# Kernel tuning notes

Hardware: AMD Instinct MI355X
Metric: run time of the kernel (lower is better)

## Reference

```python
"""Hybrid parallel-head-group backbone block (DEPTH layers) for a flow-matching generator over latent tokens.

Inputs:  x (BATCH, SEQ, D_MODEL) noisy latent tokens on a grid of width GRID_W (row = t // GRID_W, col = t % GRID_W);
         c (BATCH, D_MODEL) conditioning vector; ctx (BATCH, CTX_LEN, D_MODEL) un-noised context prefix tokens;
         c_ctx (D_MODEL,) learned modulation vector used for the context tokens; per-layer weights stacked on a
         leading DEPTH axis.
Output:  latent stream (BATCH, SEQ, D_MODEL) after the final RMSNorm.

Each layer: adaLN-modulated RMSNorm -> one combined input projection whose columns are partitioned among four
parallel head groups (bidirectional gated DeltaNet | windowed GQA with sink | chunked spatial-gating MLP |
bidirectional mLSTM) -> concatenation over head groups -> one output projection -> gated residual; then an
adaLN-modulated squared-ReLU MLP with gated residual. Context and latent tokens share all weights.
"""
import math
import jax
import jax.numpy as jnp
from jax import lax

D_MODEL = 1024
BATCH = 8
SEQ = 2048
DEPTH = 4

CTX_LEN = 256
GRID_W = 64
HEAD_DIM = 64
D_MIX = D_MODEL
GROUP_W = D_MIX // 4
N_GROUP_HEADS = GROUP_W // HEAD_DIM
N_DIR = 2
NORM_EPS = 1e-6
N_MOD = 6
GDN_HEADS = N_GROUP_HEADS
GDN_CONV = 5
GDN_CHUNK = 64
SWA_Q_HEADS = N_GROUP_HEADS
SWA_KV_HEADS = 2
SWA_WINDOW = 128
SWA_BLOCK = 128
ROPE_THETA = 10000.0
GMLP_GROUPS = N_GROUP_HEADS
GMLP_CHUNK = 128
MLSTM_HEADS = N_GROUP_HEADS
MLSTM_CHUNK = 64
D_FF = 4 * D_MODEL

IN_SPLITS = (GROUP_W, GROUP_W, GROUP_W, GROUP_W, N_DIR * GDN_HEADS, N_DIR * GDN_HEADS,
             GROUP_W, SWA_KV_HEADS * HEAD_DIM, SWA_KV_HEADS * HEAD_DIM,
             GROUP_W, GROUP_W,
             GROUP_W, GROUP_W, GROUP_W, GROUP_W, N_DIR * MLSTM_HEADS, N_DIR * MLSTM_HEADS)
D_IN = sum(IN_SPLITS)


def rmsnorm(x, w):
    xf = x.astype(jnp.float32)
    y = xf * lax.rsqrt(jnp.mean(xf * xf, axis=-1, keepdims=True) + NORM_EPS)
    return (y * w.astype(jnp.float32)).astype(x.dtype)


def l2norm(x):
    xf = x.astype(jnp.float32)
    return xf * lax.rsqrt(jnp.sum(xf * xf, axis=-1, keepdims=True) + NORM_EPS)


def heads(t, n):
    return t.reshape(t.shape[:-1] + (n, t.shape[-1] // n))


def split_cols(z):
    out, start = [], 0
    for size in IN_SPLITS:
        out.append(z[..., start:start + size])
        start += size
    return out


def modulate(h, shift, scale):
    return h * (1 + scale) + shift


def dwconv_centred(x, w):
    k, ch = w.shape
    return lax.conv_general_dilated(x, w[:, None, :].astype(x.dtype), window_strides=(1,),
                                    padding=[(k // 2, k // 2)], dimension_numbers=('NWC', 'WIO', 'NWC'),
                                    feature_group_count=ch)


def to_chunks(t, chunk):
    bsz, length, h = t.shape[:3]
    t = t.astype(jnp.float32).reshape((bsz, length // chunk, chunk, h) + t.shape[3:])
    return jnp.moveaxis(t, (1, 3), (0, 2))


def from_chunks(t):
    t = jnp.moveaxis(t, (0, 2), (1, 3))
    return t.reshape((t.shape[0], t.shape[1] * t.shape[2]) + t.shape[3:])


def gdn_scan(q, k, v, g, beta, state):
    '''Chunked gated delta rule. q,k (B,L,H,dk) l2-normalised, v (B,L,H,dv), g log-decay (B,L,H),
    beta (B,L,H), state (B,H,dk,dv): S_t = a_t (I - b_t k_t k_t^T) S_{t-1} + b_t k_t v_t^T, o_t = S_t^T q_t.'''
    dk, dv = q.shape[-1], v.shape[-1]
    q = to_chunks(q, GDN_CHUNK) * dk ** -0.5
    k = to_chunks(k, GDN_CHUNK)
    v = to_chunks(v, GDN_CHUNK)
    g = to_chunks(g, GDN_CHUNK)
    beta = to_chunks(beta, GDN_CHUNK)
    idx = jnp.arange(GDN_CHUNK)
    incl = idx[:, None] >= idx[None, :]
    strict = idx[:, None] > idx[None, :]
    gcum = jnp.cumsum(g, axis=-1)
    decay = jnp.exp(jnp.where(incl, gcum[..., :, None] - gcum[..., None, :], -jnp.inf))
    kbeta = k * beta[..., None]
    a = jnp.where(strict, jnp.einsum('nbhik,nbhjk->nbhij', kbeta, k) * decay, 0.0)
    rhs = jnp.concatenate([v * beta[..., None], kbeta * jnp.exp(gcum)[..., None]], axis=-1)
    sol = lax.linalg.triangular_solve(a + jnp.eye(GDN_CHUNK, dtype=jnp.float32), rhs,
                                      left_side=True, lower=True)
    u, w = sol[..., :dv], sol[..., dv:]
    attn = jnp.einsum('nbhik,nbhjk->nbhij', q, k) * decay
    q_dec = q * jnp.exp(gcum)[..., None]
    k_dec = k * jnp.exp(gcum[..., -1:] - gcum)[..., None]
    g_last = jnp.exp(gcum[..., -1])

    def step(s, inp):
        u_c, w_c, attn_c, q_c, k_c, gl_c = inp
        v_new = u_c - jnp.einsum('bhck,bhkv->bhcv', w_c, s)
        o = jnp.einsum('bhck,bhkv->bhcv', q_c, s) + jnp.einsum('bhij,bhjv->bhiv', attn_c, v_new)
        s = s * gl_c[..., None, None] + jnp.einsum('bhck,bhcv->bhkv', k_c, v_new)
        return s, o

    state, o = lax.scan(step, state, (u, w, attn, q_dec, k_dec, g_last))
    return from_chunks(o), state


def mlstm_scan(q, k, v, ig, fg, state):
    '''Chunkwise-parallel stabilised mLSTM. q,k (B,L,H,dk), v (B,L,H,dv), ig/fg gate pre-activations (B,L,H),
    state = (C (B,H,dk,dv), n (B,H,dk), m (B,H)); h_t = (C_t q_t) / max(|n_t.q_t|, 1) in stabilised units.'''
    dk = q.shape[-1]
    q = to_chunks(q, MLSTM_CHUNK) * dk ** -0.5
    k = to_chunks(k, MLSTM_CHUNK)
    v = to_chunks(v, MLSTM_CHUNK)
    ig = to_chunks(ig, MLSTM_CHUNK)
    logf = jax.nn.log_sigmoid(to_chunks(fg, MLSTM_CHUNK))
    idx = jnp.arange(MLSTM_CHUNK)
    incl = idx[:, None] >= idx[None, :]
    b = jnp.cumsum(logf, axis=-1)
    dmat = jnp.where(incl, b[..., :, None] - b[..., None, :] + ig[..., None, :], -jnp.inf)
    dmax = jnp.max(dmat, axis=-1)
    qk = jnp.einsum('nbhik,nbhjk->nbhij', q, k)
    b_last = b[..., -1]
    w_state = b[..., -1:] - b + ig
    w_state_max = jnp.max(w_state, axis=-1)

    def step(carry, inp):
        c_mem, n_vec, m = carry
        q_c, k_c, v_c, b_c, d_c, dmax_c, qk_c, ws_c, wsmax_c, bl_c = inp
        inter = b_c + m[..., None]
        m_t = jnp.maximum(inter, dmax_c)
        s = qk_c * jnp.exp(d_c - m_t[..., None])
        w_inter = jnp.exp(inter - m_t)
        num = (w_inter[..., None] * jnp.einsum('bhck,bhkv->bhcv', q_c, c_mem)
               + jnp.einsum('bhij,bhjv->bhiv', s, v_c))
        den = w_inter * jnp.einsum('bhck,bhk->bhc', q_c, n_vec) + jnp.sum(s, axis=-1)
        h = num / jnp.maximum(jnp.abs(den), jnp.exp(-m_t))[..., None]
        m_new = jnp.maximum(bl_c + m, wsmax_c)
        carry_decay = jnp.exp(bl_c + m - m_new)
        k_w = k_c * jnp.exp(ws_c - m_new[..., None])[..., None]
        c_mem = carry_decay[..., None, None] * c_mem + jnp.einsum('bhck,bhcv->bhkv', k_w, v_c)
        n_vec = carry_decay[..., None] * n_vec + jnp.sum(k_w, axis=-2)
        return (c_mem, n_vec, m_new), h

    state, h = lax.scan(step, state, (q, k, v, b, dmat, dmax, qk, w_state, w_state_max, b_last))
    return from_chunks(h), state


def bidirectional_prefixed(scan_fn, ctx_seq, ctx_gates, lat_seq, lat_gates, state0):
    '''Per direction: scan the context from state0, then scan the latent tokens from that direction's final
    context state. Gate tensors are (B, L, N_DIR, H); direction d uses slice d. Outputs summed over directions.'''
    out_x, out_c = 0.0, 0.0
    for d in range(N_DIR):
        flip = (lambda t: jnp.flip(t, axis=1)) if d == 1 else (lambda t: t)
        c_args = [flip(t) for t in ctx_seq] + [flip(gt[:, :, d]) for gt in ctx_gates]
        x_args = [flip(t) for t in lat_seq] + [flip(gt[:, :, d]) for gt in lat_gates]
        o_c, ctx_state = scan_fn(*c_args, state0)
        o_x, _ = scan_fn(*x_args, ctx_state)
        out_c = out_c + flip(o_c)
        out_x = out_x + flip(o_x)
    return out_x, out_c


def gdn_mixer(lat, cx, conv_w, a_log, dt_bias, norm_w):
    dtype = lat[0].dtype

    def branch(q, k, v, a, b):
        qkv = jax.nn.silu(dwconv_centred(jnp.concatenate([q, k, v], axis=-1), conv_w))
        q, k, v = jnp.split(qkv, 3, axis=-1)
        g = -jnp.exp(a_log.astype(jnp.float32)) * jax.nn.softplus(
            heads(a.astype(jnp.float32), N_DIR) + dt_bias.astype(jnp.float32))
        beta = jax.nn.sigmoid(heads(b.astype(jnp.float32), N_DIR))
        seq = (l2norm(heads(q, GDN_HEADS)), l2norm(heads(k, GDN_HEADS)), heads(v, GDN_HEADS))
        return seq, (g, beta)

    (sx, gx), (sc, gcx) = branch(*lat[:3], *lat[4:]), branch(*cx[:3], *cx[4:])
    state0 = jnp.zeros((lat[0].shape[0], GDN_HEADS, HEAD_DIM, HEAD_DIM), jnp.float32)
    ox, oc = bidirectional_prefixed(gdn_scan, sc, gcx, sx, gx, state0)

    def finish(o, z):
        o = rmsnorm(o, norm_w) * jax.nn.silu(heads(z.astype(jnp.float32), GDN_HEADS))
        return o.reshape(o.shape[:2] + (GROUP_W,)).astype(dtype)

    return finish(ox, lat[3]), finish(oc, cx[3])


def axial_rope(length, dtype):
    rows = length // GRID_W
    row = jnp.repeat(jnp.arange(rows), GRID_W).astype(jnp.float32)
    col = (jnp.arange(rows * GRID_W) % GRID_W).astype(jnp.float32)
    n_freq = HEAD_DIM // 4
    inv = jnp.power(ROPE_THETA, -jnp.arange(n_freq, dtype=jnp.float32) / n_freq)
    ang = jnp.concatenate([row[:, None] * inv, col[:, None] * inv], axis=-1)
    return jnp.cos(ang)[:, None, :].astype(dtype), jnp.sin(ang)[:, None, :].astype(dtype)


def apply_rope(t, cos, sin):
    half = t.shape[-1] // 2
    t1, t2 = t[..., :half], t[..., half:]
    return jnp.concatenate([t1 * cos - t2 * sin, t1 * sin + t2 * cos], axis=-1)


def sink_softmax(sink_logit, scores):
    sk = jnp.broadcast_to(sink_logit, scores.shape[:-1] + (1,))
    return jax.nn.softmax(jnp.concatenate([sk, scores], axis=-1), axis=-1)[..., 1:]


def banded_window_attention(q, k, v, kc, vc, sink):
    bsz, length, hq, dh = q.shape
    hkv = k.shape[2]
    grp = hq // hkv
    blk = SWA_BLOCK
    nb = length // blk
    scale = dh ** -0.5
    qb = q.reshape(bsz, nb, blk, hkv, grp, dh)

    def band(t):
        tp = jnp.pad(t, ((0, 0), (blk, blk), (0, 0), (0, 0))).reshape(bsz, nb + 2, blk, hkv, dh)
        return jnp.concatenate([tp[:, :-2], tp[:, 1:-1], tp[:, 2:]], axis=2)

    kb, vb = band(k), band(v)
    s_loc = jnp.einsum('bnqhgd,bnkhd->bnhgqk', qb, kb).astype(jnp.float32) * scale
    s_ctx = jnp.einsum('bnqhgd,bchd->bnhgqc', qb, kc).astype(jnp.float32) * scale
    qi = jnp.arange(blk)[:, None]
    kj = jnp.arange(3 * blk)[None, :]
    kpos = jnp.arange(nb)[:, None, None] * blk + kj[None] - blk
    mask = (jnp.abs(kj - blk - qi) <= SWA_WINDOW)[None] & (kpos >= 0) & (kpos < length)
    s_loc = jnp.where(mask[None, :, None, None], s_loc, -jnp.inf)
    sk = sink.astype(jnp.float32).reshape(hkv, grp)[None, None, :, :, None, None]
    p = sink_softmax(sk, jnp.concatenate([s_loc, s_ctx], axis=-1)).astype(v.dtype)
    p_loc, p_ctx = p[..., :3 * blk], p[..., 3 * blk:]
    o = (jnp.einsum('bnhgqk,bnkhd->bnqhgd', p_loc, vb)
         + jnp.einsum('bnhgqc,bchd->bnqhgd', p_ctx, vc))
    return o.reshape(bsz, length, hq * dh)


def context_attention(qc, kc, vc, sink):
    bsz, lc, hq, dh = qc.shape
    hkv = kc.shape[2]
    grp = hq // hkv
    q = qc.reshape(bsz, lc, hkv, grp, dh)
    s = jnp.einsum('bqhgd,bkhd->bhgqk', q, kc).astype(jnp.float32) * dh ** -0.5
    sk = sink.astype(jnp.float32).reshape(hkv, grp)[None, :, :, None, None]
    p = sink_softmax(sk, s).astype(vc.dtype)
    return jnp.einsum('bhgqk,bkhd->bqhgd', p, vc).reshape(bsz, lc, hq * dh)


def swa_mixer(lat, cx, sink):
    qx, kx, vx = lat
    qc, kc, vc = cx
    cos, sin = axial_rope(qx.shape[1], qx.dtype)
    qx = apply_rope(heads(qx, SWA_Q_HEADS), cos, sin)
    kx = apply_rope(heads(kx, SWA_KV_HEADS), cos, sin)
    kc, vc = heads(kc, SWA_KV_HEADS), heads(vc, SWA_KV_HEADS)
    o_x = banded_window_attention(qx, kx, heads(vx, SWA_KV_HEADS), kc, vc, sink)
    o_c = context_attention(heads(qc, SWA_Q_HEADS), kc, vc, sink)
    return o_x, o_c


def gmlp_mixer(u, v, w_s, b_s, norm_w):
    bsz, length, _ = u.shape
    n = length // GMLP_CHUNK
    u = jax.nn.gelu(u)
    v = rmsnorm(jax.nn.gelu(v), norm_w)
    vb = v.reshape(bsz, n, GMLP_CHUNK, GMLP_GROUPS, GROUP_W // GMLP_GROUPS)
    mixed = jnp.einsum('gpq,bnqgd->bnpgd', w_s, vb) + b_s.T[None, None, :, :, None]
    return u * mixed.reshape(bsz, length, GROUP_W)


def mlstm_mixer(lat, cx, ig_bias, fg_bias, norm_w):
    dtype = lat[0].dtype

    def branch(q, k, v, i, f):
        seq = (heads(q, MLSTM_HEADS), heads(k, MLSTM_HEADS), heads(v, MLSTM_HEADS))
        gates = (heads(i.astype(jnp.float32), N_DIR) + ig_bias.astype(jnp.float32),
                 heads(f.astype(jnp.float32), N_DIR) + fg_bias.astype(jnp.float32))
        return seq, gates

    (sx, gx), (sc, gcx) = branch(*lat[:3], *lat[4:]), branch(*cx[:3], *cx[4:])
    bsz = lat[0].shape[0]
    state0 = (jnp.zeros((bsz, MLSTM_HEADS, HEAD_DIM, HEAD_DIM), jnp.float32),
              jnp.zeros((bsz, MLSTM_HEADS, HEAD_DIM), jnp.float32),
              jnp.zeros((bsz, MLSTM_HEADS), jnp.float32))
    hx, hc = bidirectional_prefixed(mlstm_scan, sc, gcx, sx, gx, state0)

    def finish(h, o):
        h = rmsnorm(h, norm_w.reshape(MLSTM_HEADS, HEAD_DIM)).reshape(h.shape[:2] + (GROUP_W,))
        return (jax.nn.sigmoid(o.astype(jnp.float32)) * h).astype(dtype)

    return finish(hx, lat[3]), finish(hc, cx[3])


def token_mixing(hx, hc, w_in, gdn_conv_w, gdn_a_log, gdn_dt_bias, gdn_norm_w, swa_sink,
                 gmlp_w_s, gmlp_b_s, gmlp_norm_w, mlstm_ig_bias, mlstm_fg_bias, mlstm_norm_w):
    zx = split_cols(hx @ w_in)
    zc = split_cols(hc @ w_in)
    a_x, a_c = gdn_mixer(zx[0:6], zc[0:6], gdn_conv_w, gdn_a_log, gdn_dt_bias, gdn_norm_w)
    b_x, b_c = swa_mixer(zx[6:9], zc[6:9], swa_sink)
    c_x = gmlp_mixer(zx[9], zx[10], gmlp_w_s, gmlp_b_s, gmlp_norm_w)
    c_c = gmlp_mixer(zc[9], zc[10], gmlp_w_s, gmlp_b_s, gmlp_norm_w)
    d_x, d_c = mlstm_mixer(zx[11:17], zc[11:17], mlstm_ig_bias, mlstm_fg_bias, mlstm_norm_w)
    mix_x = jnp.concatenate([a_x, b_x, c_x, d_x], axis=-1)
    mix_c = jnp.concatenate([a_c, b_c, c_c, d_c], axis=-1)
    return mix_x, mix_c


def channel_mlp(h, w1, w2):
    return jnp.square(jax.nn.relu(h @ w1)) @ w2


def setup_inputs(seed: int = 0) -> dict:
    key = jax.random.key(seed)
    ks = iter(jax.random.split(key, 32))
    f32 = jnp.float32

    def nrm(shape, s):
        return jax.random.normal(next(ks), shape, f32) * s

    x = nrm((BATCH, SEQ, D_MODEL), 1.0)
    c = nrm((BATCH, D_MODEL), 1.0)
    ctx = nrm((BATCH, CTX_LEN, D_MODEL), 1.0)
    c_ctx = nrm((D_MODEL,), 1.0)
    ada_w = nrm((DEPTH, D_MODEL, N_MOD * D_MODEL), 0.5 * D_MODEL ** -0.5)
    ada_b = nrm((DEPTH, N_MOD * D_MODEL), 0.02)
    norm1_w = 1.0 + nrm((DEPTH, D_MODEL), 0.02)
    norm2_w = 1.0 + nrm((DEPTH, D_MODEL), 0.02)
    w_in = nrm((DEPTH, D_MODEL, D_IN), D_MODEL ** -0.5)
    w_out = nrm((DEPTH, D_MIX, D_MODEL), D_MIX ** -0.5)
    gdn_conv_w = nrm((DEPTH, GDN_CONV, 3 * GROUP_W), GDN_CONV ** -0.5)
    gdn_a_log = jnp.log(jax.random.uniform(next(ks), (DEPTH, N_DIR, GDN_HEADS), f32, 1.0, 16.0))
    dt = jnp.exp(jax.random.uniform(next(ks), (DEPTH, N_DIR, GDN_HEADS), f32,
                                    math.log(1e-3), math.log(1e-1)))
    gdn_dt_bias = dt + jnp.log(-jnp.expm1(-dt))
    gdn_norm_w = 1.0 + nrm((DEPTH, HEAD_DIM), 0.02)
    swa_sink = nrm((DEPTH, SWA_Q_HEADS), 1.0)
    gmlp_w_s = nrm((DEPTH, GMLP_GROUPS, GMLP_CHUNK, GMLP_CHUNK), GMLP_CHUNK ** -0.5)
    gmlp_b_s = 1.0 + nrm((DEPTH, GMLP_GROUPS, GMLP_CHUNK), 0.02)
    gmlp_norm_w = 1.0 + nrm((DEPTH, GROUP_W), 0.02)
    mlstm_ig_bias = nrm((DEPTH, N_DIR, MLSTM_HEADS), 0.1)
    mlstm_fg_bias = 3.0 + 3.0 * jax.random.uniform(next(ks), (DEPTH, N_DIR, MLSTM_HEADS), f32)
    mlstm_norm_w = 1.0 + nrm((DEPTH, GROUP_W), 0.02)
    mlp_w1 = nrm((DEPTH, D_MODEL, D_FF), D_MODEL ** -0.5)
    mlp_w2 = nrm((DEPTH, D_FF, D_MODEL), D_FF ** -0.5)
    final_norm_w = 1.0 + nrm((D_MODEL,), 0.02)
    return {'x': x, 'c': c, 'ctx': ctx, 'c_ctx': c_ctx, 'ada_w': ada_w, 'ada_b': ada_b,
            'norm1_w': norm1_w, 'norm2_w': norm2_w, 'w_in': w_in, 'w_out': w_out,
            'gdn_conv_w': gdn_conv_w, 'gdn_a_log': gdn_a_log, 'gdn_dt_bias': gdn_dt_bias,
            'gdn_norm_w': gdn_norm_w, 'swa_sink': swa_sink, 'gmlp_w_s': gmlp_w_s, 'gmlp_b_s': gmlp_b_s,
            'gmlp_norm_w': gmlp_norm_w, 'mlstm_ig_bias': mlstm_ig_bias, 'mlstm_fg_bias': mlstm_fg_bias,
            'mlstm_norm_w': mlstm_norm_w, 'mlp_w1': mlp_w1, 'mlp_w2': mlp_w2, 'final_norm_w': final_norm_w}


def reference(x, c, ctx, c_ctx, ada_w, ada_b, norm1_w, norm2_w, w_in, w_out, gdn_conv_w, gdn_a_log,
              gdn_dt_bias, gdn_norm_w, swa_sink, gmlp_w_s, gmlp_b_s, gmlp_norm_w, mlstm_ig_bias,
              mlstm_fg_bias, mlstm_norm_w, mlp_w1, mlp_w2, final_norm_w):
    for l in range(DEPTH):
        last = l == DEPTH - 1
        mod_x = jnp.split((jax.nn.silu(c) @ ada_w[l] + ada_b[l])[:, None, :], N_MOD, axis=-1)
        mod_c = jnp.split((jax.nn.silu(c_ctx) @ ada_w[l] + ada_b[l])[None, None, :], N_MOD, axis=-1)
        hx = modulate(rmsnorm(x, norm1_w[l]), mod_x[0], mod_x[1])
        hc = modulate(rmsnorm(ctx, norm1_w[l]), mod_c[0], mod_c[1])
        mix_x, mix_c = token_mixing(hx, hc, w_in[l], gdn_conv_w[l], gdn_a_log[l], gdn_dt_bias[l],
                                    gdn_norm_w[l], swa_sink[l], gmlp_w_s[l], gmlp_b_s[l], gmlp_norm_w[l],
                                    mlstm_ig_bias[l], mlstm_fg_bias[l], mlstm_norm_w[l])
        x = x + mod_x[2] * (mix_x @ w_out[l])
        x = x + mod_x[5] * channel_mlp(modulate(rmsnorm(x, norm2_w[l]), mod_x[3], mod_x[4]),
                                       mlp_w1[l], mlp_w2[l])
        if not last:
            ctx = ctx + mod_c[2] * (mix_c @ w_out[l])
            ctx = ctx + mod_c[5] * channel_mlp(modulate(rmsnorm(ctx, norm2_w[l]), mod_c[3], mod_c[4]),
                                               mlp_w1[l], mlp_w2[l])
    return rmsnorm(x, final_norm_w)
```

## Files before the change

kernel.hip:

```cpp
#include <hip/hip_runtime.h>
#include <cstdio>
#include <cstdint>
#ifndef MK_PER_PHASE
#define MK_PER_PHASE 0
#endif
#define PROBE_KIND -1
#define PROBE_SUB 0
namespace pg8 {
#define PG8_LAS __attribute__((address_space(3)))
typedef unsigned short bf16_t;
typedef short bf16x8 __attribute__((ext_vector_type(8)));
typedef float f32x4 __attribute__((ext_vector_type(4)));
typedef unsigned u32x4 __attribute__((ext_vector_type(4)));
constexpr int BM = 256, BK = 64, HALF = 128, HTB = HALF * BK * 2  , STAGE_BYTES = 8 * HTB, NXCD = 8, WGM = 8;

__host__ __device__ __forceinline__ int lds_byte(int r, int c) { const int st = (r >> 4) * 2 + (c >> 5), rr = r & 15, cc = c & 31, ob = rr * 64 + cc * 2; return st * 1024 + (ob ^ (((ob >> 9) & 1) << 5)); }
__host__ __device__ __forceinline__ void stage_rc(int b, int& R, int& C) { const int st = b / 1024, sb = b % 1024, swz = sb ^ (((sb >> 9) & 1) << 5); R = (st >> 1) * 16 + swz / 64; C = (st & 1) * 32 + (swz % 64) / 2; }
__host__ __device__ __forceinline__ int perm32(int rho) { const int n = rho >> 4, i = rho & 15; return 8 * (i >> 2) + 4 * n + (i & 3); }

struct Unit { int pm, pn; };
struct Gemm { const bf16_t* A; const bf16_t* Bt; int M, N, K; };

struct StaticOrder {
    int nM, nN, nwg, G, c;
    __host__ __device__ void init(int M, int N, int G_, int c_) { nM = M / BM; nN = N / BM; nwg = nM * nN; G = G_; c = c_; }
    __host__ __device__ bool next(int i, Unit& u) const {
        const long L = (long)i * G + c; if (L >= nwg) return false;
        int wgid = (int)L; { const int q = nwg / NXCD, r = nwg % NXCD, xcd = wgid % NXCD, off = wgid / NXCD; wgid = (xcd < r ? xcd * (q + 1) : r * (q + 1) + (xcd - r) * q) + off; }
        const int nig = WGM * nN, gid = wgid / nig, fm = gid * WGM, gsz = (nM - fm) < WGM ? (nM - fm) : WGM;
        u.pm = fm + ((wgid % nig) % gsz); u.pn = (wgid % nig) / gsz; return true;
    }
    __device__ __forceinline__ void a_ready(const Unit&) const {}
    __device__ __forceinline__ void done(const Unit&) const {}
};

__device__ __forceinline__ unsigned cvt_pk_bf16(float lo, float hi) { unsigned r; asm volatile("v_cvt_pk_bf16_f32 %0, %1, %2" : "=v"(r) : "v"(lo), "v"(hi)); return r; }

template <int ACT  > struct EpiBf16 {
    static constexpr bool PERM = true, AFTER_DRAIN = false;
    bf16_t* O; int ldc;
    __device__ __forceinline__ void operator()(const f32x4 (&acc)[2][2][4][2], const Unit& u, int wr, int wc, int fr, int fq) const {
        const int row0 = u.pm * BM + wr * 64 + fr; const int col0 = u.pn * BM + wc * 32 + 8 * fq;
#pragma unroll
        for (int ai = 0; ai < 2; ++ai)
#pragma unroll
            for (int m = 0; m < 4; ++m) { bf16_t* rowp = O + (size_t)(row0 + ai * HALF + m * 16) * ldc + col0;
#pragma unroll
                for (int bj = 0; bj < 2; ++bj) { f32x4 v0 = acc[ai][bj][m][0], v1 = acc[ai][bj][m][1];
                    if (ACT == 1) {
#pragma unroll
                        for (int e = 0; e < 4; ++e) { float a = fmaxf(v0[e], 0.f), b = fmaxf(v1[e], 0.f); v0[e] = a * a; v1[e] = b * b; } }
                    u32x4 w; w.x = cvt_pk_bf16(v0[0], v0[1]); w.y = cvt_pk_bf16(v0[2], v0[3]); w.z = cvt_pk_bf16(v1[0], v1[1]); w.w = cvt_pk_bf16(v1[2], v1[3]);
                    *(u32x4*)(rowp + bj * HALF) = w; } }
    }
};

struct EpiResid {
    static constexpr bool PERM = false, AFTER_DRAIN = false;
    float* xlat; float* xctx; const float* gmod;
    __device__ __forceinline__ void operator()(const f32x4 (&acc)[2][2][4][2], const Unit& u, int wr, int wc, int fr, int fq) const {
        const int bm = u.pm < 64 ? (u.pm >> 3) : 8;
        float* base = u.pm < 64 ? xlat + (size_t)u.pm * BM * 1024 : xctx + (size_t)(u.pm - 64) * BM * 1024;
        const float* g = gmod + bm * 6144;
        const int col0 = u.pn * BM + wc * 32 + 4 * fq;
        f32x4 gv[2][2];
#pragma unroll
        for (int bj = 0; bj < 2; ++bj)
#pragma unroll
            for (int n = 0; n < 2; ++n) gv[bj][n] = *(const f32x4*)(g + col0 + bj * HALF + n * 16);
#pragma unroll
        for (int ai = 0; ai < 2; ++ai)
#pragma unroll
            for (int m = 0; m < 4; ++m) { float* rowp = base + (size_t)(ai * HALF + wr * 64 + m * 16 + fr) * 1024 + col0;
                f32x4 xv[2][2];
#pragma unroll
                for (int bj = 0; bj < 2; ++bj)
#pragma unroll
                    for (int n = 0; n < 2; ++n) xv[bj][n] = *(const f32x4*)(rowp + bj * HALF + n * 16);
#pragma unroll
                for (int bj = 0; bj < 2; ++bj)
#pragma unroll
                    for (int n = 0; n < 2; ++n) *(f32x4*)(rowp + bj * HALF + n * 16) = xv[bj][n] + gv[bj][n] * acc[ai][bj][m][n];
                if (m & 1) asm volatile("" ::: "memory"); }
    }
};

template <class Epi, class Sched, bool ALIGN_EPI = false, bool SP2 = false>
__device__ __forceinline__ void gemm_phase(PG8_LAS unsigned char* lds, const Gemm g, const Sched& S, const Epi& E, int tid_in) {
    int tid_o = tid_in; asm volatile("" : "+v"(tid_o)); const int tid = tid_o, wid = __builtin_amdgcn_readfirstlane(tid >> 6), lane = tid & 63, wr = wid >> 2, wc = wid & 3, fr = lane & 15, fq = lane >> 4;
    const int K = g.K, nt = K / BK;
    unsigned voffA[2], voffB[2];
#pragma unroll
    for (int i = 0; i < 2; ++i) { int R, C; stage_rc(tid * 16 + i * 8192, R, C); const int Rb = Epi::PERM ? ((R & ~31) + perm32(R & 31)) : R;
        voffA[i] = (unsigned)(R * K + C) * 2u; voffB[i] = (unsigned)(Rb * K + C) * 2u; }
    const size_t kstep = (size_t)(BK * 2);
    const size_t hstep = (size_t)HALF * K * 2;
    const size_t tstep = 2 * hstep;
    const unsigned ldsw = (unsigned)wid * 1024u;
    const int aoff = lds_byte(wr * 64 + fr, fq * 8), boff = lds_byte(wc * 32 + fr, fq * 8);
#define PG8_SA(b, h) (((b) * 2 + (h)) * HTB)
#define PG8_SB(b, h) ((4 + (b) * 2 + (h)) * HTB)
#define PG8_STAGE(bufoff, gbase, voff) do { _Pragma("unroll") for (int _i = 0; _i < 2; ++_i) \
        __builtin_amdgcn_global_load_lds((const unsigned*)((const char*)(gbase) + (voff)[_i]), (PG8_LAS unsigned*)(lds + (bufoff) + ldsw + _i * 8192), 16, 0, 0); } while (0)
#define PG8_LDA(dst, b, h) do { _Pragma("unroll") for (int m = 0; m < 4; ++m) _Pragma("unroll") for (int k = 0; k < 2; ++k) dst[m][k] = *(const PG8_LAS bf16x8*)(lds + PG8_SA(b, h) + aoff + m * 2048 + k * 1024); } while (0)
#define PG8_LDB(dst, b, h) do { _Pragma("unroll") for (int n = 0; n < 2; ++n) _Pragma("unroll") for (int k = 0; k < 2; ++k) dst[n][k] = *(const PG8_LAS bf16x8*)(lds + PG8_SB(b, h) + boff + n * 2048 + k * 1024); } while (0)
#define PG8_MMA(ai, bj, At, Bt) do { __builtin_amdgcn_s_setprio(1); _Pragma("unroll") for (int m = 0; m < 4; ++m) _Pragma("unroll") for (int n = 0; n < 2; ++n) _Pragma("unroll") for (int k = 0; k < 2; ++k) \
        acc[ai][bj][m][n] = __builtin_amdgcn_mfma_f32_16x16x32_bf16(Bt[n][k], At[m][k], acc[ai][bj][m][n], 0, 0, 0); __builtin_amdgcn_s_setprio(0); } while (0)
#define PG8_WAIT_V(n) asm volatile("s_waitcnt vmcnt(" #n ")" ::: "memory")
#define PG8_WAIT_L(n) asm volatile("s_waitcnt lgkmcnt(" #n ")" ::: "memory")
#define PG8_BAR __builtin_amdgcn_s_barrier()
#define PG8_SCHED __builtin_amdgcn_sched_barrier(0)
    Unit cur, nxt; int ui = 0;
    if (!S.next(0, cur)) return;
    f32x4 acc[2][2][4][2];
#pragma unroll
    for (int a = 0; a < 2; ++a)
#pragma unroll
        for (int b = 0; b < 2; ++b)
#pragma unroll
            for (int m = 0; m < 4; ++m)
#pragma unroll
                for (int n = 0; n < 2; ++n) acc[a][b][m][n] = (f32x4){0.f, 0.f, 0.f, 0.f};
    bf16x8 At[4][2], B0[2][2], B1[2][2];
    const char* cA = (const char*)g.A + (size_t)cur.pm * tstep; const char* cB = (const char*)g.Bt + (size_t)cur.pn * tstep;
    S.a_ready(cur);
    if constexpr (SP2) {
        PG8_STAGE(PG8_SB(0, 0), cB, voffB); PG8_STAGE(PG8_SB(0, 1), cB + hstep, voffB); PG8_STAGE(PG8_SA(0, 0), cA, voffA); PG8_STAGE(PG8_SA(0, 1), cA + hstep, voffA);
        if (wr == 1) PG8_BAR;
        PG8_WAIT_V(2); PG8_BAR;
        PG8_STAGE(PG8_SB(1, 0), cB + kstep, voffB); PG8_STAGE(PG8_SA(1, 0), cA + kstep, voffA); PG8_STAGE(PG8_SB(1, 1), cB + hstep + kstep, voffB);
        PG8_WAIT_V(6); PG8_BAR;
    } else {
        PG8_STAGE(PG8_SB(0, 0), cB, voffB); PG8_STAGE(PG8_SA(0, 0), cA, voffA); PG8_STAGE(PG8_SB(0, 1), cB + hstep, voffB); PG8_STAGE(PG8_SA(0, 1), cA + hstep, voffA);
        if (wr == 1) PG8_BAR;
        PG8_WAIT_V(4); PG8_BAR;
        PG8_STAGE(PG8_SB(1, 0), cB + kstep, voffB); PG8_STAGE(PG8_SA(1, 0), cA + kstep, voffA); PG8_STAGE(PG8_SB(1, 1), cB + hstep + kstep, voffB);
        PG8_WAIT_V(6); PG8_BAR;
    }
    for (;;) {
        const bool has_next = S.next(ui + 1, nxt);
        const char* nA = has_next ? (const char*)g.A + (size_t)nxt.pm * tstep : cA; const char* nB = has_next ? (const char*)g.Bt + (size_t)nxt.pn * tstep : cB;
        for (int t = 0; t < nt; t += 2) {
            const bool last = (t == nt - 2);
            const char* a1 = cA + (size_t)(t + 1) * kstep;
            const char* a2 = last ? nA : cA + (size_t)(t + 2) * kstep; const char* b2 = last ? nB : cB + (size_t)(t + 2) * kstep;
            const char* a3 = a2 + kstep; const char* b3 = b2 + kstep;
            if (last && has_next) S.a_ready(nxt);
            if constexpr (SP2) {
            PG8_LDB(B0, 0, 0); PG8_LDB(B1, 0, 1); PG8_SCHED; PG8_LDA(At, 0, 0); PG8_STAGE(PG8_SA(1, 1), a1 + hstep, voffA);
            PG8_WAIT_V(8); PG8_WAIT_L(0); PG8_BAR; PG8_MMA(0, 0, At, B0); PG8_MMA(0, 1, At, B1); PG8_BAR; PG8_SCHED;
            PG8_LDA(At, 0, 1); PG8_STAGE(PG8_SB(0, 0), b2, voffB); PG8_STAGE(PG8_SB(0, 1), b2 + hstep, voffB); PG8_STAGE(PG8_SA(0, 0), a2, voffA);
            PG8_WAIT_V(8); PG8_WAIT_L(0); PG8_BAR; PG8_MMA(1, 0, At, B0); PG8_MMA(1, 1, At, B1); PG8_BAR; PG8_SCHED;
            PG8_LDB(B0, 1, 0); PG8_LDB(B1, 1, 1); PG8_SCHED; PG8_LDA(At, 1, 0); PG8_STAGE(PG8_SA(0, 1), a2 + hstep, voffA);
            PG8_WAIT_V(8); PG8_WAIT_L(0); PG8_BAR; PG8_MMA(0, 0, At, B0); PG8_MMA(0, 1, At, B1); PG8_BAR; PG8_SCHED;
            PG8_LDA(At, 1, 1); PG8_STAGE(PG8_SB(1, 0), b3, voffB); PG8_STAGE(PG8_SB(1, 1), b3 + hstep, voffB); PG8_STAGE(PG8_SA(1, 0), a3, voffA);
            PG8_WAIT_V(8); PG8_WAIT_L(0); PG8_BAR; PG8_MMA(1, 0, At, B0); PG8_MMA(1, 1, At, B1); PG8_BAR; PG8_SCHED;
            } else {
            PG8_LDB(B0, 0, 0); PG8_SCHED; PG8_LDA(At, 0, 0); PG8_STAGE(PG8_SA(1, 1), a1 + hstep, voffA);
            PG8_WAIT_L(8); PG8_BAR; PG8_WAIT_L(0); PG8_MMA(0, 0, At, B0); PG8_BAR; PG8_SCHED;
            PG8_LDB(B1, 0, 1); PG8_STAGE(PG8_SB(0, 0), b2, voffB);
            PG8_BAR; PG8_WAIT_L(0); PG8_MMA(0, 1, At, B1); PG8_BAR;
            PG8_LDA(At, 0, 1); PG8_STAGE(PG8_SA(0, 0), a2, voffA);
            PG8_BAR; PG8_WAIT_L(0); PG8_MMA(1, 0, At, B0); PG8_BAR; PG8_SCHED;
            PG8_STAGE(PG8_SB(0, 1), b2 + hstep, voffB);
            PG8_WAIT_V(6); PG8_BAR; PG8_MMA(1, 1, At, B1); PG8_BAR;
            PG8_LDB(B0, 1, 0); PG8_SCHED; PG8_LDA(At, 1, 0); PG8_STAGE(PG8_SA(0, 1), a2 + hstep, voffA);
            PG8_WAIT_L(8); PG8_BAR; PG8_WAIT_L(0); PG8_MMA(0, 0, At, B0); PG8_BAR; PG8_SCHED;
            PG8_LDB(B1, 1, 1); PG8_STAGE(PG8_SB(1, 0), b3, voffB);
            PG8_BAR; PG8_WAIT_L(0); PG8_MMA(0, 1, At, B1); PG8_BAR;
            PG8_LDA(At, 1, 1); PG8_STAGE(PG8_SA(1, 0), a3, voffA);
            PG8_BAR; PG8_WAIT_L(0); PG8_MMA(1, 0, At, B0); PG8_BAR; PG8_SCHED;
            PG8_STAGE(PG8_SB(1, 1), b3 + hstep, voffB);
            PG8_WAIT_V(6); PG8_BAR; PG8_MMA(1, 1, At, B1); PG8_BAR;
            }
        }
        if constexpr (ALIGN_EPI) { if (wr == 0) PG8_BAR; }
        if constexpr (!Epi::AFTER_DRAIN) { E(acc, cur, wr, wc, fr, fq); S.done(cur); }
        if (!has_next) break;
#pragma unroll
        for (int a = 0; a < 2; ++a)
#pragma unroll
            for (int b = 0; b < 2; ++b)
#pragma unroll
                for (int m = 0; m < 4; ++m)
#pragma unroll
                    for (int n = 0; n < 2; ++n) acc[a][b][m][n] = (f32x4){0.f, 0.f, 0.f, 0.f};
        cur = nxt; cA = nA; cB = nB; ++ui;
        if constexpr (ALIGN_EPI) { if (wr == 1) PG8_BAR; }
    }
    PG8_WAIT_V(0);
    if constexpr (!ALIGN_EPI) { if (wr == 0) PG8_BAR; }
    PG8_BAR;
    if constexpr (Epi::AFTER_DRAIN) { E.fused(acc, cur, wr, wc, fr, fq, lds, wid, lane); S.done(cur); }
#undef PG8_SA
#undef PG8_SB
#undef PG8_STAGE
#undef PG8_LDA
#undef PG8_LDB
#undef PG8_MMA
#undef PG8_WAIT_V
#undef PG8_WAIT_L
#undef PG8_BAR
#undef PG8_SCHED
}
}
constexpr int NWAVES = 8;
constexpr int NB = 8, SEQ = 2048, CTXL = 256, D = 1024, DEPTH = 4, FF = 4096;
constexpr int MLAT = NB * SEQ, MCTX = NB * CTXL, MALL = MLAT + MCTX;
constexpr int ZW = 3328;
constexpr int ZC_GQ = 0, ZC_GK = 256, ZC_GV = 512, ZC_GZ = 768, ZC_SQ = 1024, ZC_SK = 1280, ZC_SV = 1408, ZC_MU = 1536, ZC_MV = 1792,
              ZC_LQ = 2048, ZC_LK = 2304, ZC_LV = 2560, ZC_LO = 2816, ZC_GA = 3072, ZC_GB = 3080, ZC_LI = 3088, ZC_LF = 3096;
constexpr float EPS = 1e-6f;
constexpr size_t MiB = 1u << 20;
constexpr size_t WS_CTL = 0, CTL_ZERO_BYTES = 65536;
constexpr size_t WS_MOD = 1 * MiB;
constexpr size_t WS_WIN = 2 * MiB, WS_WOUT = 9 * MiB, WS_W1 = 11 * MiB, WS_W2 = 19 * MiB, WS_WSP = 27 * MiB;
constexpr size_t WS_CHS = 27 * MiB + 512 * 1024;
constexpr size_t WS_GLG = 27 * MiB + 768 * 1024;
constexpr size_t WS_XC = 29 * MiB;
constexpr size_t WS_H = 37 * MiB;
constexpr size_t WS_MIX = 73 * MiB;
constexpr size_t WS_Z = 109 * MiB;
constexpr size_t WS_PG = 226 * MiB;
constexpr size_t WS_PM = 298 * MiB;
constexpr size_t WS_HID = 109 * MiB;
constexpr size_t WS_END = 343 * MiB;
constexpr int CW_BAR = 1024;
constexpr int LDS_BYTES = 147456;
constexpr int MISC_OFF = 131072 + 8192;

#define LAS __attribute__((address_space(3)))
typedef unsigned short bf16_t;
typedef unsigned v4u __attribute__((ext_vector_type(4)));
typedef unsigned v2u __attribute__((ext_vector_type(2)));
typedef float f32x4 __attribute__((ext_vector_type(4)));
typedef short bf16x8 __attribute__((ext_vector_type(8)));
#define LDS_WAIT() asm volatile("s_waitcnt lgkmcnt(0)" ::: "memory")
#define VM_WAIT() asm volatile("s_waitcnt vmcnt(0)" ::: "memory")
__device__ __forceinline__ unsigned f2bf(float f) { unsigned u = __builtin_bit_cast(unsigned, f); return (u + 0x7fffu + ((u >> 16) & 1u)) >> 16; }
__device__ __forceinline__ unsigned pk2(float lo, float hi) { return f2bf(lo) | (f2bf(hi) << 16); }
__device__ __forceinline__ float bf2f(unsigned v) { return __builtin_bit_cast(float, v << 16); }
__device__ __forceinline__ float bflo(unsigned w) { return __builtin_bit_cast(float, w << 16); }
__device__ __forceinline__ float bfhi(unsigned w) { return __builtin_bit_cast(float, w & 0xffff0000u); }
__device__ __forceinline__ float wave_sum(float v) {
#pragma unroll
    for (int o = 1; o < 64; o <<= 1) v += __shfl_xor(v, o);
    return v;
}
__device__ __forceinline__ float sigmoidf_(float x) { return 1.f / (1.f + __expf(-x)); }
__device__ __forceinline__ float siluf_(float x) { return x / (1.f + __expf(-x)); }
__device__ __forceinline__ float softplusf_(float x) { return x > 20.f ? x : log1pf(expf(x)); }
__device__ __forceinline__ float logsigf_(float x) { return x >= 0.f ? -log1pf(expf(-x)) : x - log1pf(expf(x)); }
__device__ __forceinline__ float geluf_(float x) { const float u = 0.7978845608028654f * (x + 0.044715f * x * x * x); return 0.5f * x * (1.f + tanhf(u)); }
template <int KS> __device__ __forceinline__ f32x4 mma_ll(const LAS bf16_t* A, int lda, const LAS bf16_t* Bt, int ldb, f32x4 acc, int lane) {
    const LAS bf16_t* ap = A + (lane & 15) * lda + 8 * (lane >> 4);
    const LAS bf16_t* bp = Bt + (lane & 15) * ldb + 8 * (lane >> 4);
#pragma unroll
    for (int ks = 0; ks < KS; ++ks) {
        const bf16x8 a = *(const LAS bf16x8*)(ap + 32 * ks); const bf16x8 b = *(const LAS bf16x8*)(bp + 32 * ks);
        acc = __builtin_amdgcn_mfma_f32_16x16x32_bf16(a, b, acc, 0, 0, 0);
    }
    return acc;
}
__device__ __forceinline__ v2u pack4(const f32x4 v) { v2u r; r.x = pk2(v[0], v[1]); r.y = pk2(v[2], v[3]); return r; }
__device__ __forceinline__ f32x4 unpack4(const v2u w) { f32x4 r; r[0] = bflo(w.x); r[1] = bfhi(w.x); r[2] = bflo(w.y); r[3] = bfhi(w.y); return r; }
__device__ __forceinline__ int chunk_row0(int b, int cidx) { return cidx < 4 ? MLAT + b * CTXL + cidx * 64 : b * SEQ + (cidx - 4) * 64; }

#define XB_TMO      128
#define XB_XCNT(j)  (256  + 64 * (j))
#define XB_XSUB(j)  (1280 + 64 * (j))
#define XB_XGEN(j)  (2304 + 64 * (j))
#define XB_TOP      3328
#define XB_TOPGEN   3392
#define XCD_BAR_WORDS 3456
#define XB_SPIN_CAP (1u << 18)

__device__ __forceinline__ unsigned xb_ld(unsigned* p)              { return __hip_atomic_load(p, __ATOMIC_RELAXED, __HIP_MEMORY_SCOPE_AGENT); }
__device__ __forceinline__ unsigned xb_add(unsigned* p, unsigned v) { return __hip_atomic_fetch_add(p, v, __ATOMIC_RELAXED, __HIP_MEMORY_SCOPE_AGENT); }
__device__ __forceinline__ unsigned xb_xcc_id() { return (unsigned)__builtin_amdgcn_s_getreg((3 << 11) | 20) & 0xFu; }
#define XB_SPIN(cond, bar) do { unsigned _sp = 0; while (cond) { __builtin_amdgcn_s_sleep(1); \
    if ((++_sp & 255u) == 0u) { if (xb_ld(&(bar)[XB_TMO])) break; if (_sp > XB_SPIN_CAP) { atomicAdd(&(bar)[XB_TMO], 1u); break; } } } } while (0)

struct XcdBarrier {
    unsigned* bar; unsigned x;
    volatile LAS unsigned* st;
};

__device__ __forceinline__ XcdBarrier xcd_barrier_post(unsigned* bar, volatile LAS unsigned* st, int tid) {
    XcdBarrier b; b.bar = bar; b.x = xb_xcc_id(); b.st = st;
    if (tid == 0) (void)xb_add(&bar[XB_XCNT(b.x)], 1u);
    return b;
}
__device__ __forceinline__ void xcd_barrier_complete(unsigned* bar, unsigned x, unsigned& nloc, unsigned& nx) {
    const unsigned G = gridDim.x * gridDim.y * gridDim.z;
    unsigned sum, cnt, mine, sp = 0u;
    for (;;) {
        sum = 0u; cnt = 0u; mine = 0u;
#pragma unroll
        for (unsigned j = 0; j < 16; ++j) { const unsigned c = xb_ld(&bar[XB_XCNT(j)]); sum += c; cnt += (c > 0u) ? 1u : 0u; mine = (j == x) ? c : mine; }
        if (sum == G) break;
        __builtin_amdgcn_s_sleep(1);
        if ((++sp & 255u) == 0u) { if (xb_ld(&bar[XB_TMO])) break; if (sp > XB_SPIN_CAP) { atomicAdd(&bar[XB_TMO], 1u); break; } }
    }
    nloc = mine > 0u ? mine : 1u; nx = cnt > 0u ? cnt : 1u;
}

__device__ __forceinline__ void xcd_barrier(const XcdBarrier& b, int tid) {
    asm volatile("s_waitcnt vmcnt(0)" ::: "memory");
    __syncthreads();
    if (tid == 0) {
        unsigned* bar = b.bar;
        __builtin_amdgcn_s_waitcnt(0);
        unsigned nloc = b.st[0], nx = b.st[1];
        if (nloc == 0u) { xcd_barrier_complete(bar, b.x, nloc, nx); b.st[0] = nloc; b.st[1] = nx; }
        const unsigned old = xb_add(&bar[XB_XSUB(b.x)], 1u);
        const unsigned gen = old / nloc;
        if (old + 1u == (gen + 1u) * nloc) {
            __builtin_amdgcn_fence(__ATOMIC_RELEASE, "agent");
            asm volatile("s_waitcnt vmcnt(0)" ::: "memory");
            const unsigned og = xb_add(&bar[XB_TOP], 1u);
            const unsigned tg = og / nx;
            if (og + 1u == (tg + 1u) * nx) xb_add(&bar[XB_TOPGEN], 1u);
            else XB_SPIN(xb_ld(&bar[XB_TOPGEN]) == tg, bar);
            __builtin_amdgcn_fence(__ATOMIC_ACQUIRE, "agent");
            xb_add(&bar[XB_XGEN(b.x)], 1u);
            asm volatile("s_waitcnt vmcnt(0)" ::: "memory");
        } else {
            XB_SPIN(xb_ld(&bar[XB_XGEN(b.x)]) == gen, bar);
            __builtin_amdgcn_fence(__ATOMIC_ACQUIRE, "agent");
            asm volatile("s_waitcnt vmcnt(0)" ::: "memory");
        }
    }
    __syncthreads();
}

struct Frame {
    LAS unsigned char* lds;
    int wave, G, gw, NGW;
    const float *x, *c, *ctx, *cctx, *ada_w, *ada_b, *norm1_w, *norm2_w, *w_in, *w_out, *conv_w, *a_log, *dt_bias, *gdn_norm_w, *sink, *w_s, *b_s,
                *gmlp_norm_w, *ig_bias, *fg_bias, *mlstm_norm_w, *w1, *w2, *final_w;
    float* out; unsigned char* ws;
    float *MOD, *XC, *CHS, *GLG, *GLM, *WI, *PEND;
    bf16_t *WIN, *WOUT, *W1, *W2, *WSP, *H, *MIX, *Z, *PG, *PM, *HID;
};

__device__ __forceinline__ int fresh_lane() { int t; asm volatile("v_mbcnt_lo_u32_b32 %0, -1, 0\n\tv_mbcnt_hi_u32_b32 %0, -1, %0" : "=v"(t)); return t; }
__device__ __forceinline__ void phase_mod(const Frame& F) {
    LAS float* sact = (LAS float*)F.lds;
    const int lane0 = fresh_lane(), tid0 = F.wave * 64 + lane0;
    for (int i = tid0; i < 9 * 1024; i += NWAVES * 64) { const float v = i < 8192 ? F.c[i] : F.cctx[i - 8192]; sact[i] = v / (1.f + expf(-v)); }
    __syncthreads();
    for (int task = F.gw; task < DEPTH * 384; task += F.NGW) {
        const int lane = fresh_lane();
        const int l = task / 384, cg = task % 384, col = cg * 16 + (lane & 15), kq = lane >> 4;
        const float* w = F.ada_w + (size_t)l * 1024 * 6144 + col;
        float acc[9];
#pragma unroll
        for (int b = 0; b < 9; ++b) acc[b] = 0.f;
#pragma unroll 4
        for (int k = kq; k < 1024; k += 4) { const float wv = w[(size_t)k * 6144];
#pragma unroll
            for (int b = 0; b < 9; ++b) acc[b] += sact[b * 1024 + k] * wv; }
#pragma unroll
        for (int b = 0; b < 9; ++b) { acc[b] += __shfl_xor(acc[b], 16); acc[b] += __shfl_xor(acc[b], 32); }
        if (kq == 0) { const float bias = F.ada_b[l * 6144 + col];
#pragma unroll
            for (int b = 0; b < 9; ++b) F.MOD[(l * 9 + b) * 6144 + col] = acc[b] + bias; }
    }
    __syncthreads();
}

__device__ __forceinline__ void transpose_item(const float* W, int K, int N, int Ndst, bf16_t* WT, LAS float* scr, int item, int lane, bool remap) {
    const int nblk = Ndst / 32, kb = item / nblk, nb = item % nblk, k0 = 64 * kb, n0 = 32 * nb;
    const int n = n0 + (lane & 31);
    const int src = remap ? (n < 1024 ? n : n < 3072 ? n + 16 : n < 3088 ? n - 2048 : n < 3104 ? n : -1) : n;
#pragma unroll 8
    for (int i = 0; i < 32; ++i) { const int kk = 2 * i + (lane >> 5); scr[kk * 33 + (lane & 31)] = src >= 0 ? W[(size_t)(k0 + kk) * N + src] : 0.f; }
    LDS_WAIT(); asm volatile("" ::: "memory");
    const int c = lane & 7;
#pragma unroll
    for (int j = 0; j < 4; ++j) { const int nn = (lane >> 3) + 8 * j; const LAS float* s = scr + (8 * c) * 33 + nn;
        v4u o; o.x = pk2(s[0 * 33], s[1 * 33]); o.y = pk2(s[2 * 33], s[3 * 33]); o.z = pk2(s[4 * 33], s[5 * 33]); o.w = pk2(s[6 * 33], s[7 * 33]);
        *(v4u*)(WT + (size_t)(n0 + nn) * K + k0 + 8 * c) = o; }
    LDS_WAIT(); asm volatile("" ::: "memory");
}
__device__ __forceinline__ void convert_weights(const Frame& F, int l) {
    LAS float* scr = (LAS float*)(F.lds + F.wave * 16384);
    constexpr int I_IN = 16 * (ZW / 32), I_OUT = 16 * 32, I_1 = 16 * 128, I_2 = 64 * 32, I_S = 128;
    for (int it = F.gw; it < I_IN + I_OUT + I_1 + I_2 + I_S; it += F.NGW) {
        int r = it; const int lane = fresh_lane();
        if (r < I_IN) { transpose_item(F.w_in + (size_t)l * 1024 * 3104, 1024, 3104, ZW, F.WIN, scr, r, lane, true); continue; } r -= I_IN;
        if (r < I_OUT) { transpose_item(F.w_out + (size_t)l * 1024 * 1024, 1024, 1024, 1024, F.WOUT, scr, r, lane, false); continue; } r -= I_OUT;
        if (r < I_1) { transpose_item(F.w1 + (size_t)l * 1024 * 4096, 1024, 4096, 4096, F.W1, scr, r, lane, false); continue; } r -= I_1;
        if (r < I_2) { transpose_item(F.w2 + (size_t)l * 4096 * 1024, 4096, 1024, 1024, F.W2, scr, r, lane, false); continue; } r -= I_2;
        { const float* s = F.w_s + (size_t)l * 65536 + r * 512 + lane * 8; const f32x4 a = *(const f32x4*)s, b = *(const f32x4*)(s + 4);
          v4u o; o.x = pk2(a[0], a[1]); o.y = pk2(a[2], a[3]); o.z = pk2(b[0], b[1]); o.w = pk2(b[2], b[3]); *(v4u*)(F.WSP + r * 512 + lane * 8) = o; }
    }
}

__device__ __forceinline__ void phase_norm(const Frame& F, int l, int which, int nrows) {
    const float* nwp = (which == 0 ? F.norm1_w : F.norm2_w) + l * 1024;
    const bool init = (which == 0 && l == 0);
    for (int m = F.gw; m < nrows; m += F.NGW) {
        const int lane = fresh_lane();
        const bool lat = m < MLAT; const int bm = lat ? (m >> 11) : 8;
        float* xrow = lat ? F.out + (size_t)m * 1024 : F.XC + (size_t)(m - MLAT) * 1024;
        const float* src = init ? (lat ? F.x + (size_t)m * 1024 : F.ctx + (size_t)(m - MLAT) * 1024) : xrow;
        const float* mod = F.MOD + (l * 9 + bm) * 6144 + (which == 0 ? 0 : 3 * 1024);
        f32x4 v[4]; float s = 0.f;
#pragma unroll
        for (int j = 0; j < 4; ++j) { v[j] = *(const f32x4*)(src + 256 * j + 4 * lane); s += (v[j][0] * v[j][0] + v[j][1] * v[j][1]) + (v[j][2] * v[j][2] + v[j][3] * v[j][3]); }
        const float rstd = 1.0f / sqrtf(wave_sum(s) * (1.f / 1024.f) + EPS);
#pragma unroll
        for (int j = 0; j < 4; ++j) {
            const int col = 256 * j + 4 * lane;
            if (init) *(f32x4*)(xrow + col) = v[j];
            const f32x4 nw = *(const f32x4*)(nwp + col), sh = *(const f32x4*)(mod + col), sc = *(const f32x4*)(mod + 1024 + col);
            const f32x4 hh = (v[j] * rstd * nw) * (sc + 1.0f) + sh;
            *(v2u*)(F.H + (size_t)m * 1024 + col) = pack4(hh);
        }
    }
}
__device__ __forceinline__ void phase_final(const Frame& F, bool poison) {
    for (int m = F.gw; m < MLAT; m += F.NGW) {
        const int lane = fresh_lane();
        float* xrow = F.out + (size_t)m * 1024;
        f32x4 v[4]; float s = 0.f;
#pragma unroll
        for (int j = 0; j < 4; ++j) { v[j] = *(const f32x4*)(xrow + 256 * j + 4 * lane); s += (v[j][0] * v[j][0] + v[j][1] * v[j][1]) + (v[j][2] * v[j][2] + v[j][3] * v[j][3]); }
        float rstd = 1.0f / sqrtf(wave_sum(s) * (1.f / 1024.f) + EPS);
        if (poison) rstd = __builtin_nanf("");
#pragma unroll
        for (int j = 0; j < 4; ++j) { const int col = 256 * j + 4 * lane; const f32x4 nw = *(const f32x4*)(F.final_w + col); *(f32x4*)(xrow + col) = v[j] * rstd * nw; }
    }
}

__device__ __forceinline__ void ew_unit(const Frame& F, int l, int rg) {
    const int r0 = rg * 16;
    const int t_o = F.wave * 64 + fresh_lane();
    const int tid = t_o, lane_ = t_o & 63, wave_ = __builtin_amdgcn_readfirstlane(t_o >> 6);
#pragma unroll 1
    for (int j = 0; j < 6; ++j) {
        const int idx = tid + 512 * j, rr = idx / 192, pr = idx % 192, hd = pr >> 5, f = pr & 31, row = r0 + rr;
        const int col = (hd < 4 ? ZC_SQ + hd * 64 : ZC_SK + (hd - 4) * 64) + f;
        bf16_t* p = F.Z + (size_t)row * ZW + col;
        if (row < MLAT) {
            const int t = row & (SEQ - 1); const float pos = (float)(f < 16 ? (t >> 6) : (t & 63));
            const float inv = powf(10000.0f, -(float)(f & 15) * (1.0f / 16.0f));
            const float ang = pos * inv; const float cs = cosf(ang), sn = sinf(ang);
            const float t1 = bf2f(p[0]), t2 = bf2f(p[32]); const float sc = hd < 4 ? 0.125f : 1.0f;
            p[0] = (bf16_t)f2bf((t1 * cs - t2 * sn) * sc); p[32] = (bf16_t)f2bf((t1 * sn + t2 * cs) * sc);
        } else if (hd < 4) {
            p[0] = (bf16_t)f2bf(bf2f(p[0]) * 0.125f); p[32] = (bf16_t)f2bf(bf2f(p[32]) * 0.125f);
        }
    }
#pragma unroll 1
    for (int j = 0; j < 2; ++j) {
        const int row = r0 + 2 * wave_ + j;
        bf16_t* pu = F.Z + (size_t)row * ZW + ZC_MU + 4 * lane_; bf16_t* pv = F.Z + (size_t)row * ZW + ZC_MV + 4 * lane_;
        f32x4 u = unpack4(*(const v2u*)pu), v = unpack4(*(const v2u*)pv); float ss = 0.f;
#pragma unroll
        for (int e = 0; e < 4; ++e) { u[e] = geluf_(u[e]); v[e] = geluf_(v[e]); ss += v[e] * v[e]; }
        const float rs = 1.0f / sqrtf(wave_sum(ss) * (1.f / 256.f) + EPS);
        const f32x4 nw = *(const f32x4*)(F.gmlp_norm_w + l * 256 + 4 * lane_);
        *(v2u*)pu = pack4(u); *(v2u*)pv = pack4(v * rs * nw);
    }
}
__device__ __forceinline__ void chs_unit(const Frame& F, int l, int ck) {
    const int b = ck / 36, cidx = ck % 36, row0 = chunk_row0(b, cidx);
    const int t = F.wave * 64 + fresh_lane();
    LAS float* G = (LAS float*)F.lds;
#pragma unroll
    for (int j = 0; j < 2; ++j) { const int idx = t + 512 * j, p = idx >> 4, c = idx & 15, dh = c & 7;
        const float raw = bf2f(F.Z[(size_t)(row0 + p) * ZW + ZC_LI + c]);
        G[c * 64 + p] = c < 8 ? raw + F.ig_bias[l * 8 + dh] : logsigf_(raw + F.fg_bias[l * 8 + dh]); }
    __syncthreads();
    if (t < 8) { const int d = t >> 2, h = t & 3; float bsum = 0.f, mx = -1e30f;
        for (int i = 0; i < 64; ++i) { const int p = d ? 63 - i : i; bsum += G[(8 + t) * 64 + p]; mx = fmaxf(mx, G[t * 64 + p] - bsum); }
        float* o = F.CHS + ((((b * 4 + h) * 2 + d) * 36) + cidx) * 2; o[0] = bsum; o[1] = bsum + mx; }
    __syncthreads();
}

__device__ __forceinline__ void gdn_prep_unit(const Frame& F, int l, int u) {
    const int b = u / 144, h = (u / 36) & 3, cidx = u % 36;
    const int row0 = chunk_row0(b, cidx);
    const int seg_lo = cidx < 4 ? MLAT + b * CTXL : b * SEQ, seg_hi = seg_lo + (cidx < 4 ? CTXL : SEQ);
    const int t_o = F.wave * 64 + fresh_lane();
    const int t = t_o, lane = t & 63, w = __builtin_amdgcn_readfirstlane(t >> 6), lr = lane & 15, lq = lane >> 4;
    LAS unsigned char* L = F.lds;
    LAS bf16_t* Qs = (LAS bf16_t*)(L + 0); LAS bf16_t* Ks = (LAS bf16_t*)(L + 9216); LAS bf16_t* Kt = (LAS bf16_t*)(L + 18432); LAS bf16_t* Vt = (LAS bf16_t*)(L + 27648);
    LAS float* gS = (LAS float*)(L + 36864); LAS float* bS = gS + 128; LAS float* gcS = gS + 256; LAS float* totS = gS + 384;
    LAS float* As = (LAS float*)(L + 38912);
    LAS float* CV = (LAS float*)(L + 38912);
    LAS bf16_t* UT = (LAS bf16_t*)(L + 38912); LAS bf16_t* UTd = UT + 4608; LAS bf16_t* WT = UT + 9216; LAS bf16_t* WTd = UT + 13824;
    LAS bf16_t* Tb = (LAS bf16_t*)(L + 75776);
    LAS bf16_t* At = (LAS bf16_t*)(L + 112640);
    if (t < 384) {
        const int pair = t % 96, rg = t / 96, c0 = 2 * pair, part = c0 >> 6, d0 = c0 & 63, zcol = part * 256 + h * 64 + d0;
        float cw[5][2];
#pragma unroll
        for (int j = 0; j < 5; ++j) { const float* wp = F.conv_w + (size_t)(l * 5 + j) * 768 + part * 256 + h * 64 + d0; cw[j][0] = wp[0]; cw[j][1] = wp[1]; }
        float win[20][2];
#pragma unroll
        for (int rr = 0; rr < 20; ++rr) { const int row = row0 + rg * 16 - 2 + rr; unsigned wv = 0u;
            if (row >= seg_lo && row < seg_hi) wv = *(const unsigned*)(F.Z + (size_t)row * ZW + zcol);
            win[rr][0] = bflo(wv); win[rr][1] = bfhi(wv); }
#pragma unroll
        for (int i = 0; i < 16; ++i) { float a0 = 0.f, a1 = 0.f;
#pragma unroll
            for (int j = 0; j < 5; ++j) { a0 += cw[j][0] * win[i + j][0]; a1 += cw[j][1] * win[i + j][1]; }
            CV[(rg * 16 + i) * 196 + c0] = siluf_(a0); CV[(rg * 16 + i) * 196 + c0 + 1] = siluf_(a1); }
    } else {
        const int tt = t - 384, d = tt >> 6, p = tt & 63; const bf16_t* zr = F.Z + (size_t)(row0 + p) * ZW;
        const float a = bf2f(zr[ZC_GA + d * 4 + h]), bb = bf2f(zr[ZC_GB + d * 4 + h]);
        gS[d * 64 + p] = -expf(F.a_log[l * 8 + d * 4 + h]) * softplusf_(a + F.dt_bias[l * 8 + d * 4 + h]);
        bS[d * 64 + p] = sigmoidf_(bb);
    }
    __syncthreads();
    {
        const int combo = t >> 2, sub = t & 3, row = combo & 63, part = combo >> 6;
        float v[16]; float ss = 0.f;
#pragma unroll
        for (int i = 0; i < 16; ++i) { v[i] = CV[row * 196 + part * 64 + sub * 16 + i]; ss += v[i] * v[i]; }
        ss += __shfl_xor(ss, 1); ss += __shfl_xor(ss, 2);
        const float rs = 1.0f / sqrtf(ss + EPS);
        LAS bf16_t* dst = (part == 0 ? Qs : Ks) + row * 72 + sub * 16;
        v4u o0, o1;
        o0.x = pk2(v[0] * rs, v[1] * rs); o0.y = pk2(v[2] * rs, v[3] * rs); o0.z = pk2(v[4] * rs, v[5] * rs); o0.w = pk2(v[6] * rs, v[7] * rs);
        o1.x = pk2(v[8] * rs, v[9] * rs); o1.y = pk2(v[10] * rs, v[11] * rs); o1.z = pk2(v[12] * rs, v[13] * rs); o1.w = pk2(v[14] * rs, v[15] * rs);
        *(LAS v4u*)dst = o0; *(LAS v4u*)(dst + 8) = o1;
        if (part == 1) {
#pragma unroll
            for (int i = 0; i < 16; ++i) Kt[(sub * 16 + i) * 72 + row] = (bf16_t)f2bf(v[i] * rs);
        }
        const int vrow = t & 63, dg = t >> 6;
#pragma unroll
        for (int i = 0; i < 8; ++i) Vt[(dg * 8 + i) * 72 + vrow] = (bf16_t)f2bf(CV[vrow * 196 + 128 + dg * 8 + i]);
        if (t < 128) { const int d = t >> 6, p = t & 63; float s = 0.f, tot = 0.f;
            for (int r = 0; r < 64; ++r) { const float g = gS[d * 64 + r]; tot += g; if (d == 0 ? (r <= p) : (r >= p)) s += g; }
            gcS[d * 64 + p] = s; if (p == 0) totS[d] = tot; }
    }
    __syncthreads();
#pragma unroll
    for (int k2 = 0; k2 < 2; ++k2) {
        const int tt = 2 * w + k2, mt = tt >> 2, nt = tt & 3;
        f32x4 accG = {0.f, 0.f, 0.f, 0.f}, accQ = {0.f, 0.f, 0.f, 0.f};
        accG = mma_ll<2>(Ks + mt * 16 * 72, 72, Ks + nt * 16 * 72, 72, accG, lane);
        accQ = mma_ll<2>(Ks + mt * 16 * 72, 72, Qs + nt * 16 * 72, 72, accQ, lane);
        const int n = nt * 16 + lr, m0 = mt * 16 + 4 * lq;
#pragma unroll
        for (int d = 0; d < 2; ++d) {
            const float gcn = gcS[d * 64 + n], bn = bS[d * 64 + n];
            f32x4 av, tv;
#pragma unroll
            for (int i = 0; i < 4; ++i) { const int m = m0 + i; const float gcm = gcS[d * 64 + m];
                const bool strict = d == 0 ? (m < n) : (m > n); const bool incl = d == 0 ? (m <= n) : (m >= n);
                const float e = __expf(incl ? (gcn - gcm) : 0.f);
                av[i] = strict ? bn * accG[i] * e : 0.f; tv[i] = incl ? 0.125f * accQ[i] * e : 0.f; }
            if (d == 0) *(LAS f32x4*)(As + n * 68 + m0) = av;
            else { f32x4 rv; rv[0] = av[3]; rv[1] = av[2]; rv[2] = av[1]; rv[3] = av[0]; *(LAS f32x4*)(As + 4352 + (63 - n) * 68 + 60 - m0) = rv; }
            *(LAS v2u*)(At + d * 4608 + n * 72 + m0) = pack4(tv);
        }
    }
    __syncthreads();
    if (w < 2) {
        const int d = w; const LAS float* Ad = As + d * 4352;
        float tr[64]; int lane_o = lane;
#pragma unroll
        for (int i = 0; i < 64; ++i) {
            float a0 = 0.f, a1 = 0.f, a2 = 0.f, a3 = 0.f;
#pragma unroll
            for (int j4 = 0; j4 < i; j4 += 4) {
                const f32x4 av = *(const LAS f32x4*)(Ad + i * 68 + j4);
                a0 += av[0] * tr[j4];
                if (j4 + 1 < i) a1 += av[1] * tr[j4 + 1];
                if (j4 + 2 < i) a2 += av[2] * tr[j4 + 2];
                if (j4 + 3 < i) a3 += av[3] * tr[j4 + 3];
            }
            asm volatile("" : "+v"(lane_o) :: "memory");
            tr[i] = (lane_o == i ? 1.f : 0.f) - ((a0 + a1) + (a2 + a3));
        }
        const int pb = d ? 63 - lane : lane; const float sb = bS[d * 64 + pb], sbe = sb * __expf(gcS[d * 64 + pb]);
        LAS bf16_t* T0 = Tb + d * 9216; LAS bf16_t* T1 = T0 + 4608;
#pragma unroll
        for (int i = 0; i < 64; ++i) { const int pa = d ? 63 - i : i; T0[pa * 72 + pb] = (bf16_t)f2bf(tr[i] * sb); T1[pa * 72 + pb] = (bf16_t)f2bf(tr[i] * sbe); }
    }
    __syncthreads();
#pragma unroll 1
    for (int d = 0; d < 2; ++d) {
        const int ud = u * 2 + d; const float tot = totS[d];
        const LAS bf16_t* T0 = Tb + d * 9216; const LAS bf16_t* T1 = T0 + 4608; const LAS bf16_t* Ad = At + d * 4608;
        {
            const bool isw = w >= 4; const LAS bf16_t* Aop = isw ? T1 : T0; const LAS bf16_t* Bop = isw ? Kt : Vt;
            LAS bf16_t* o0 = isw ? WT : UT; LAS bf16_t* o1 = isw ? WTd : UTd;
#pragma unroll
            for (int k4 = 0; k4 < 4; ++k4) { const int tt = (w & 3) * 4 + k4, mt = tt >> 2, nt = tt & 3;
                f32x4 acc = {0.f, 0.f, 0.f, 0.f}; acc = mma_ll<2>(Aop + mt * 16 * 72, 72, Bop + nt * 16 * 72, 72, acc, lane);
                const int n = nt * 16 + lr, m0 = mt * 16 + 4 * lq; f32x4 dv;
#pragma unroll
                for (int i = 0; i < 4; ++i) dv[i] = acc[i] * __expf(tot - gcS[d * 64 + m0 + i]);
                *(LAS v2u*)(o0 + n * 72 + m0) = pack4(acc); *(LAS v2u*)(o1 + n * 72 + m0) = pack4(dv); }
        }
        __syncthreads();
        {
            const int prod = w >> 1; bf16_t* gout = F.PG + (size_t)ud * 16384 + prod * 4096;
            const LAS bf16_t* Aop = prod == 0 ? WTd : prod == 1 ? Kt : prod == 2 ? WT : Ad;
            const LAS bf16_t* Bop = prod == 0 ? Kt : prod == 1 ? UTd : prod == 2 ? Ad : UT;
#pragma unroll
            for (int k8 = 0; k8 < 8; ++k8) { const int tt = (w & 1) * 8 + k8, mt = tt >> 2, nt = tt & 3;
                f32x4 acc = {0.f, 0.f, 0.f, 0.f}; acc = mma_ll<2>(Aop + mt * 16 * 72, 72, Bop + nt * 16 * 72, 72, acc, lane);
                const int n = nt * 16 + lr, m0 = mt * 16 + 4 * lq;
                if (prod == 2) { const f32x4 qv = unpack4(*(const LAS v2u*)(Qs + n * 72 + m0)); const float e = 0.125f * __expf(gcS[d * 64 + n]); acc = qv * e - acc; }
                const int off = (prod == 0 || prod == 2) ? ((nt * 2 + (mt >> 1)) * 64 + ((mt & 1) * 2 + (lq >> 1)) * 16 + lr) * 8 + 4 * (lq & 1) : ((mt * 4 + nt) * 64 + lane) * 4;
                *(v2u*)(gout + off) = pack4(acc); }
        }
        if (t == 0) F.GLG[ud] = __expf(tot);
        __syncthreads();
    }
}

__device__ __forceinline__ void mlstm_prep_unit(const Frame& F, int l, int u) {
    const int b = u / 144, h = (u / 36) & 3, cidx = u % 36;
    const int row0 = chunk_row0(b, cidx);
    const int t_o = F.wave * 64 + fresh_lane();
    const int t = t_o, lane = t & 63, w = __builtin_amdgcn_readfirstlane(t >> 6), lr = lane & 15, lq = lane >> 4;
    LAS unsigned char* L = F.lds;
    LAS bf16_t* Qs = (LAS bf16_t*)(L + 0); LAS bf16_t* Ks = (LAS bf16_t*)(L + 9216); LAS bf16_t* Vta = (LAS bf16_t*)(L + 18432);
    LAS bf16_t* Kte = (LAS bf16_t*)(L + 29952);
    LAS bf16_t* S0 = (LAS bf16_t*)(L + 48384);
    LAS float* igS = (LAS float*)(L + 66816); LAS float* lfS = igS + 128; LAS float* bS = igS + 256; LAS float* dmS = igS + 384; LAS float* rS = igS + 512;
    LAS float* flS = igS + 640; LAS float* eS = igS + 768; LAS float* mpS = igS + 896; LAS float* chS = igS + 904;
    {
        const int r = t >> 3, seg = t & 7; const bf16_t* zr = F.Z + (size_t)(row0 + r) * ZW + h * 64 + seg * 8;
        const v4u q = *(const v4u*)(zr + ZC_LQ), k = *(const v4u*)(zr + ZC_LK), v = *(const v4u*)(zr + ZC_LV);
        *(LAS v4u*)(Qs + r * 72 + seg * 8) = q; *(LAS v4u*)(Ks + r * 72 + seg * 8) = k;
        Vta[(seg * 8 + 0) * 72 + r] = (bf16_t)(v.x & 0xffffu); Vta[(seg * 8 + 1) * 72 + r] = (bf16_t)(v.x >> 16);
        Vta[(seg * 8 + 2) * 72 + r] = (bf16_t)(v.y & 0xffffu); Vta[(seg * 8 + 3) * 72 + r] = (bf16_t)(v.y >> 16);
        Vta[(seg * 8 + 4) * 72 + r] = (bf16_t)(v.z & 0xffffu); Vta[(seg * 8 + 5) * 72 + r] = (bf16_t)(v.z >> 16);
        Vta[(seg * 8 + 6) * 72 + r] = (bf16_t)(v.w & 0xffffu); Vta[(seg * 8 + 7) * 72 + r] = (bf16_t)(v.w >> 16);
#pragma unroll
        for (int j = 0; j < 2; ++j) { const int idx = t + 512 * j, rr = 64 + (idx >> 6), cc = idx & 63; Vta[rr * 72 + cc] = (bf16_t)(rr == 64 ? 0x3F80u : 0u); }
        if (t < 128) { const int d = t >> 6, p = t & 63; const bf16_t* zg = F.Z + (size_t)(row0 + p) * ZW;
            igS[d * 64 + p] = bf2f(zg[ZC_LI + d * 4 + h]) + F.ig_bias[l * 8 + d * 4 + h];
            lfS[d * 64 + p] = logsigf_(bf2f(zg[ZC_LF + d * 4 + h]) + F.fg_bias[l * 8 + d * 4 + h]); }
        if (t >= 128 && t < 272) chS[t - 128] = F.CHS[(size_t)((b * 4 + h) * 2) * 72 + (t - 128)];
    }
    __syncthreads();
    if (t < 128) { const int d = t >> 6, p = t & 63; float s = 0.f;
        for (int r = 0; r < 64; ++r) if (d == 0 ? (r <= p) : (r >= p)) s += lfS[d * 64 + r];
        bS[d * 64 + p] = s; }
    else if (t < 130) { const int d = t - 128; const int step_of = d ? (cidx < 4 ? 3 - cidx : 39 - cidx) : cidx; float m = 0.f;
        for (int s = 0; s < step_of; ++s) { const int ci = d ? (s < 4 ? 3 - s : 39 - s) : s; m = fmaxf(chS[d * 72 + ci * 2] + m, chS[d * 72 + ci * 2 + 1]); }
        mpS[d] = m; }
    __syncthreads();
    if (t < 128) { const int d = t >> 6, p = t & 63; float mxp = -1e30f, mxall = -1e30f;
        for (int j = 0; j < 64; ++j) { const float v = igS[d * 64 + j] - bS[d * 64 + j]; mxall = fmaxf(mxall, v); if (d == 0 ? (j <= p) : (j >= p)) mxp = fmaxf(mxp, v); }
        const float bp = bS[d * 64 + p], dmax = bp + mxp, bl = d == 0 ? bS[63] : bS[64], wsmax = bl + mxall, mprev = mpS[d];
        const float mnew = fmaxf(bl + mprev, wsmax), cd = expf(bl + mprev - mnew), e2 = expf(wsmax - mnew);
        const float mt = fmaxf(bp + mprev, dmax);
        dmS[d * 64 + p] = dmax; rS[d * 64 + p] = expf(dmax - mt); flS[d * 64 + p] = expf(-mt);
        eS[d * 64 + p] = expf(bl - bp + igS[d * 64 + p] - wsmax) * e2;
        const int ud = u * 2 + d; F.WI[ud * 64 + p] = 0.125f * expf(bp + mprev - mt); if (p == 0) F.GLM[ud] = cd; }
    __syncthreads();
    {
        const int d = t >> 8, tt = t & 255, p = tt & 63, dg = tt >> 6; const float e = eS[d * 64 + p];
#pragma unroll
        for (int i = 0; i < 16; ++i) Kte[d * 4608 + (dg * 16 + i) * 72 + p] = (bf16_t)f2bf(bf2f(Ks[p * 72 + dg * 16 + i]) * e);
#pragma unroll
        for (int k2 = 0; k2 < 2; ++k2) { const int tl = 2 * w + k2, mt = tl >> 2, nt = tl & 3;
            f32x4 acc = {0.f, 0.f, 0.f, 0.f}; acc = mma_ll<2>(Ks + mt * 16 * 72, 72, Qs + nt * 16 * 72, 72, acc, lane);
            const int n = nt * 16 + lr, m0 = mt * 16 + 4 * lq;
#pragma unroll
            for (int dd = 0; dd < 2; ++dd) { const float bn = bS[dd * 64 + n], dn = dmS[dd * 64 + n], rn = rS[dd * 64 + n]; f32x4 sv;
#pragma unroll
                for (int i = 0; i < 4; ++i) { const int m = m0 + i; const bool incl = dd == 0 ? (m <= n) : (m >= n);
                    const float arg = incl ? (bn - bS[dd * 64 + m] + igS[dd * 64 + m] - dn) : 0.f; sv[i] = incl ? 0.125f * acc[i] * __expf(arg) * rn : 0.f; }
                *(LAS v2u*)(S0 + dd * 4608 + n * 72 + m0) = pack4(sv); } }
    }
    __syncthreads();
    {
        const int d = w >> 2, ud = u * 2 + d; bf16_t* gO = F.PM + (size_t)ud * 10240; bf16_t* gB = gO + 5120;
#pragma unroll 2
        for (int k = 0; k < 10; ++k) { const int tl = (w & 3) * 10 + k; const bool iskv = tl >= 20; const int t2 = iskv ? tl - 20 : tl, mt = t2 / 5, nt = t2 % 5;
            const LAS bf16_t* Aop = (iskv ? Kte : S0) + d * 4608 + mt * 16 * 72;
            f32x4 acc = {0.f, 0.f, 0.f, 0.f}; acc = mma_ll<2>(Aop, 72, Vta + nt * 16 * 72, 72, acc, lane);
            const int n = nt * 16 + lr, m0 = mt * 16 + 4 * lq;
            if (!iskv && n == 65) {
#pragma unroll
                for (int i = 0; i < 4; ++i) acc[i] = flS[d * 64 + m0 + i]; }
            *(v2u*)((iskv ? gB : gO) + ((mt * 5 + nt) * 64 + lane) * 4) = pack4(acc); }
    }
    __syncthreads();
}

template <int NT> struct ScanOps { bf16x8 Qf[2], Mf[2]; v2u bv[NT], ov[NT]; float gl; f32x4 wi; };
template <bool GDN, int NT> __device__ __forceinline__ void scan_load(const Frame& F, int b, int h, int dir, int wq, int lr, int lq, int s, ScanOps<NT>& o) {
    const int cidx = dir ? (s < 4 ? 3 - s : 39 - s) : s;
    const int ud = ((b * 4 + h) * 36 + cidx) * 2 + dir;
    if (GDN) {
        const bf16_t* gM = F.PG + (size_t)ud * 16384; const bf16_t* gQ = gM + 8192;
#pragma unroll
        for (int ks = 0; ks < 2; ++ks) { o.Mf[ks] = *(const bf16x8*)(gM + ((wq * 2 + ks) * 64 + lq * 16 + lr) * 8); o.Qf[ks] = *(const bf16x8*)(gQ + ((wq * 2 + ks) * 64 + lq * 16 + lr) * 8); }
    } else {
        const bf16_t* zq = F.Z + (size_t)(chunk_row0(b, cidx) + 16 * wq + lr) * ZW + ZC_LQ + h * 64;
#pragma unroll
        for (int ks = 0; ks < 2; ++ks) { o.Qf[ks] = *(const bf16x8*)(zq + 32 * ks + 8 * lq); o.Mf[ks] = o.Qf[ks]; }
    }
    const bf16_t* gB = GDN ? F.PG + (size_t)ud * 16384 + 4096 : F.PM + (size_t)ud * 10240 + 5120;
    const bf16_t* gO = GDN ? F.PG + (size_t)ud * 16384 + 12288 : F.PM + (size_t)ud * 10240;
#pragma unroll
    for (int t = 0; t < NT; ++t) { o.bv[t] = *(const v2u*)(gB + ((wq * NT + t) * 64 + lq * 16 + lr) * 4); o.ov[t] = *(const v2u*)(gO + ((wq * NT + t) * 64 + lq * 16 + lr) * 4); }
    o.gl = GDN ? F.GLG[ud] : F.GLM[ud];
    o.wi = (f32x4){1.f, 1.f, 1.f, 1.f}; if (!GDN) o.wi = *(const f32x4*)(F.WI + ud * 64 + 16 * wq + 4 * lq);
}
struct ScanFin { f32x4 pend[4]; unsigned short gz[4][4]; };
template <bool GDN> __device__ __forceinline__ void scan_fin_load(const Frame& F, int b, int h, int dir, int wq, int lr, int lq, int s, const float* PEND, ScanFin& f) {
    const int cidx = dir ? (s < 4 ? 3 - s : 39 - s) : s; const int row0 = chunk_row0(b, cidx);
    const float* pp = PEND + (size_t)((b * 4 + h) * 36 + cidx) * 4096 + (wq * 256 + lq * 16 + lr) * 4;
#pragma unroll
    for (int t = 0; t < 4; ++t) { f.pend[t] = *(const f32x4*)(pp + t * 256);
#pragma unroll
        for (int i = 0; i < 4; ++i) f.gz[t][i] = F.Z[(size_t)(row0 + 16 * wq + 4 * lq + i) * ZW + (GDN ? ZC_GZ : ZC_LO) + h * 64 + 16 * t + lr]; }
}
__device__ __forceinline__ bool scan_first(int s) { return s < 4 ? (s <= 1) : (s <= 19); }
template <bool GDN> __device__ __forceinline__ void scan_finish(const Frame& F, int b, int h, int dir, int wq, int lr, int lq, int s, float* PEND, const f32x4 (&Oin)[4], const ScanFin& f, const float (&nwv)[4]) {
    const int cidx = dir ? (s < 4 ? 3 - s : 39 - s) : s; const int row0 = chunk_row0(b, cidx);
    float* pp = PEND + (size_t)((b * 4 + h) * 36 + cidx) * 4096 + (wq * 256 + lq * 16 + lr) * 4;
    if (scan_first(s)) {
#pragma unroll
        for (int t = 0; t < 4; ++t) *(f32x4*)(pp + t * 256) = Oin[t];
    } else {
        f32x4 O[4]; float ss[4] = {0.f, 0.f, 0.f, 0.f};
#pragma unroll
        for (int t = 0; t < 4; ++t)
#pragma unroll
            for (int i = 0; i < 4; ++i) { O[t][i] = Oin[t][i] + f.pend[t][i]; ss[i] += O[t][i] * O[t][i]; }
#pragma unroll
        for (int i = 0; i < 4; ++i) { ss[i] += __shfl_xor(ss[i], 1); ss[i] += __shfl_xor(ss[i], 2); ss[i] += __shfl_xor(ss[i], 4); ss[i] += __shfl_xor(ss[i], 8); ss[i] = 1.0f / sqrtf(ss[i] * (1.f / 64.f) + EPS); }
#pragma unroll
        for (int t = 0; t < 4; ++t) { const int dv = 16 * t + lr;
#pragma unroll
            for (int i = 0; i < 4; ++i) { const int row = row0 + 16 * wq + 4 * lq + i;
                const float g = bf2f(f.gz[t][i]);
                const float gate = GDN ? siluf_(g) : sigmoidf_(g);
                F.MIX[(size_t)row * 1024 + (GDN ? 0 : 768) + h * 64 + dv] = (bf16_t)f2bf(O[t][i] * ss[i] * nwv[t] * gate); } }
    }
}
template <bool GDN> __device__ __forceinline__ void scan_wg(const Frame& F, int l, int bh) {
    constexpr int NT = GDN ? 4 : 5;
    const int b = bh >> 2, h = bh & 3;
    const int lane = fresh_lane(), dir = F.wave >> 2, wq = F.wave & 3, lr = lane & 15, lq = lane >> 4;
    LAS bf16_t* St = (LAS bf16_t*)F.lds;
    f32x4 S[NT];
#pragma unroll
    for (int t = 0; t < NT; ++t) S[t] = (f32x4){0.f, 0.f, 0.f, 0.f};
    const float* nw = GDN ? F.gdn_norm_w + l * 64 : F.mlstm_norm_w + l * 256 + h * 64;
    float nwv[4];
#pragma unroll
    for (int t = 0; t < 4; ++t) nwv[t] = nw[16 * t + lr];
    float* PEND = F.PEND + (GDN ? (size_t)0 : (size_t)1152 * 4096);
    ScanOps<NT> cur, nxt; ScanFin fcur, fprev;
    f32x4 Oprev[4];
#pragma unroll
    for (int t = 0; t < 4; ++t) { Oprev[t] = (f32x4){0.f, 0.f, 0.f, 0.f}; fcur.pend[t] = (f32x4){0.f, 0.f, 0.f, 0.f}; fprev.pend[t] = (f32x4){0.f, 0.f, 0.f, 0.f};
#pragma unroll
        for (int i = 0; i < 4; ++i) { fcur.gz[t][i] = 0; fprev.gz[t][i] = 0; } }
    scan_load<GDN, NT>(F, b, h, dir, wq, lr, lq, 0, cur);
#pragma unroll 1
    for (int s = 0; s < 37; ++s) {
        LAS bf16_t* Sb = St + ((dir * 2 + (s & 1)) * 80) * 72;
        if (s < 36) {
#pragma unroll
            for (int t = 0; t < NT; ++t) *(LAS v2u*)(Sb + (16 * t + lr) * 72 + 16 * wq + 4 * lq) = pack4(S[t]); }
        VM_WAIT();
        __syncthreads();
        if (s > 0) {
            const int sp = s - 1;
            if (sp == 20 || sp == 2) scan_fin_load<GDN>(F, b, h, dir, wq, lr, lq, sp, PEND, fprev);
            scan_finish<GDN>(F, b, h, dir, wq, lr, lq, sp, PEND, Oprev, fprev, nwv);
        }
        if (s == 36) break;
        scan_load<GDN, NT>(F, b, h, dir, wq, lr, lq, s < 35 ? s + 1 : 35, nxt);
        if (!scan_first(s) && s != 20 && s != 2) scan_fin_load<GDN>(F, b, h, dir, wq, lr, lq, s, PEND, fcur);
        f32x4 O[NT];
#pragma unroll
        for (int t = 0; t < NT; ++t) {
            const LAS bf16_t* sp = Sb + (16 * t + lr) * 72 + 8 * lq;
            const bf16x8 s0 = *(const LAS bf16x8*)sp, s1 = *(const LAS bf16x8*)(sp + 32);
            f32x4 o = {0.f, 0.f, 0.f, 0.f};
            o = __builtin_amdgcn_mfma_f32_16x16x32_bf16(cur.Qf[0], s0, o, 0, 0, 0); o = __builtin_amdgcn_mfma_f32_16x16x32_bf16(cur.Qf[1], s1, o, 0, 0, 0);
            const f32x4 bv = unpack4(cur.bv[t]), ov = unpack4(cur.ov[t]);
            if (GDN) {
                f32x4 ms = {0.f, 0.f, 0.f, 0.f};
                ms = __builtin_amdgcn_mfma_f32_16x16x32_bf16(cur.Mf[0], s0, ms, 0, 0, 0); ms = __builtin_amdgcn_mfma_f32_16x16x32_bf16(cur.Mf[1], s1, ms, 0, 0, 0);
                S[t] = S[t] * cur.gl - ms + bv; O[t] = o + ov;
            } else { S[t] = S[t] * cur.gl + bv; O[t] = o * cur.wi + ov; }
        }
        if (!GDN) {
#pragma unroll
            for (int i = 0; i < 4; ++i) { const float den = __shfl(O[NT - 1][i], lane & 48), fl = __shfl(O[NT - 1][i], (lane & 48) + 1); const float dv = 1.0f / fmaxf(fabsf(den), fl);
#pragma unroll
                for (int t = 0; t < 4; ++t) O[t][i] *= dv; }
        }
#pragma unroll
        for (int t = 0; t < 4; ++t) Oprev[t] = O[t];
        fprev = fcur; cur = nxt;
    }
    VM_WAIT();
    __syncthreads();
}

__device__ __forceinline__ void swa_unit(const Frame& F, int l, int it) {
    const bool lat = it < 256; int b, kvh, qb;
    if (lat) { b = it >> 5; kvh = (it >> 4) & 1; qb = it & 15; } else { const int j = it - 256; b = j >> 2; kvh = (j >> 1) & 1; qb = j & 1; }
    const int t_o = F.wave * 64 + fresh_lane();
    const int t = t_o, lane = t & 63, w = __builtin_amdgcn_readfirstlane(t >> 6), lr = lane & 15, lq = lane >> 4;
    const int hq = kvh * 2 + (w >> 2), wrow = (w & 3) * 32;
    const int qrow = (lat ? b * SEQ : MLAT + b * CTXL) + qb * 128 + wrow;
    LAS bf16_t* Ksh = (LAS bf16_t*)F.lds; LAS bf16_t* Vt = Ksh + 4608; LAS bf16_t* Pw = Ksh + 9216 + w * 2304;
    bf16x8 Qf[2][2];
#pragma unroll
    for (int mt = 0; mt < 2; ++mt)
#pragma unroll
        for (int ks = 0; ks < 2; ++ks) Qf[mt][ks] = *(const bf16x8*)(F.Z + (size_t)(qrow + mt * 16 + lr) * ZW + ZC_SQ + hq * 64 + 32 * ks + 8 * lq);
    const float sk = F.sink[l * 4 + hq];
    float mi[2][4], li[2][4]; f32x4 O[2][4];
#pragma unroll
    for (int mt = 0; mt < 2; ++mt)
#pragma unroll
        for (int i = 0; i < 4; ++i) { mi[mt][i] = sk; li[mt][i] = 1.f; O[mt][i] = (f32x4){0.f, 0.f, 0.f, 0.f}; }
    const int ntile = lat ? 10 : 4;
#pragma unroll 1
    for (int kt = 0; kt < ntile; ++kt) {
        int krow, kpos0 = 0; bool masked = false;
        if (lat && kt < 6) { kpos0 = (qb - 1) * 128 + kt * 64; if (kpos0 < 0 || kpos0 >= SEQ) continue; krow = b * SEQ + kpos0; masked = true; }
        else { const int cj = lat ? kt - 6 : kt; krow = MLAT + b * CTXL + cj * 64; }
        __syncthreads();
        { const int r = t >> 3, seg = t & 7; const bf16_t* zr = F.Z + (size_t)(krow + r) * ZW + kvh * 64 + seg * 8;
          const v4u k = *(const v4u*)(zr + ZC_SK), v = *(const v4u*)(zr + ZC_SV);
          *(LAS v4u*)(Ksh + r * 72 + seg * 8) = k;
          Vt[(seg * 8 + 0) * 72 + r] = (bf16_t)(v.x & 0xffffu); Vt[(seg * 8 + 1) * 72 + r] = (bf16_t)(v.x >> 16);
          Vt[(seg * 8 + 2) * 72 + r] = (bf16_t)(v.y & 0xffffu); Vt[(seg * 8 + 3) * 72 + r] = (bf16_t)(v.y >> 16);
          Vt[(seg * 8 + 4) * 72 + r] = (bf16_t)(v.z & 0xffffu); Vt[(seg * 8 + 5) * 72 + r] = (bf16_t)(v.z >> 16);
          Vt[(seg * 8 + 6) * 72 + r] = (bf16_t)(v.w & 0xffffu); Vt[(seg * 8 + 7) * 72 + r] = (bf16_t)(v.w >> 16); }
        __syncthreads();
        f32x4 sc[2][4];
#pragma unroll
        for (int nt = 0; nt < 4; ++nt) { const LAS bf16_t* kp = Ksh + (nt * 16 + lr) * 72 + 8 * lq; const bf16x8 k0 = *(const LAS bf16x8*)kp, k1 = *(const LAS bf16x8*)(kp + 32);
#pragma unroll
            for (int mt = 0; mt < 2; ++mt) { f32x4 a = {0.f, 0.f, 0.f, 0.f};
                a = __builtin_amdgcn_mfma_f32_16x16x32_bf16(Qf[mt][0], k0, a, 0, 0, 0); a = __builtin_amdgcn_mfma_f32_16x16x32_bf16(Qf[mt][1], k1, a, 0, 0, 0); sc[mt][nt] = a; } }
#pragma unroll
        for (int mt = 0; mt < 2; ++mt) {
            float mx[4] = {-1e30f, -1e30f, -1e30f, -1e30f};
#pragma unroll
            for (int nt = 0; nt < 4; ++nt)
#pragma unroll
                for (int i = 0; i < 4; ++i) {
                    if (masked) { const int qpos = qb * 128 + wrow + mt * 16 + 4 * lq + i, kpos = kpos0 + nt * 16 + lr; const int dd = qpos - kpos; if (dd > 128 || dd < -128) sc[mt][nt][i] = -1e30f; }
                    mx[i] = fmaxf(mx[i], sc[mt][nt][i]); }
#pragma unroll
            for (int i = 0; i < 4; ++i) { mx[i] = fmaxf(mx[i], __shfl_xor(mx[i], 1)); mx[i] = fmaxf(mx[i], __shfl_xor(mx[i], 2)); mx[i] = fmaxf(mx[i], __shfl_xor(mx[i], 4)); mx[i] = fmaxf(mx[i], __shfl_xor(mx[i], 8)); }
            float al[4], rsum[4];
#pragma unroll
            for (int i = 0; i < 4; ++i) { const float mn = fmaxf(mi[mt][i], mx[i]); al[i] = __expf(mi[mt][i] - mn); mi[mt][i] = mn; rsum[i] = 0.f; }
#pragma unroll
            for (int nt = 0; nt < 4; ++nt)
#pragma unroll
                for (int i = 0; i < 4; ++i) { const float p = __expf(sc[mt][nt][i] - mi[mt][i]); rsum[i] += p; Pw[(mt * 16 + 4 * lq + i) * 72 + nt * 16 + lr] = (bf16_t)f2bf(p); }
#pragma unroll
            for (int i = 0; i < 4; ++i) { rsum[i] += __shfl_xor(rsum[i], 1); rsum[i] += __shfl_xor(rsum[i], 2); rsum[i] += __shfl_xor(rsum[i], 4); rsum[i] += __shfl_xor(rsum[i], 8); li[mt][i] = li[mt][i] * al[i] + rsum[i]; }
#pragma unroll
            for (int nt = 0; nt < 4; ++nt)
#pragma unroll
                for (int i = 0; i < 4; ++i) O[mt][nt][i] *= al[i];
        }
        LDS_WAIT(); asm volatile("" ::: "memory");
#pragma unroll
        for (int nt = 0; nt < 4; ++nt) { const LAS bf16_t* vp = Vt + (nt * 16 + lr) * 72 + 8 * lq; const bf16x8 v0 = *(const LAS bf16x8*)vp, v1 = *(const LAS bf16x8*)(vp + 32);
#pragma unroll
            for (int mt = 0; mt < 2; ++mt) { const LAS bf16_t* pp = Pw + (mt * 16 + lr) * 72 + 8 * lq; const bf16x8 p0 = *(const LAS bf16x8*)pp, p1 = *(const LAS bf16x8*)(pp + 32);
                O[mt][nt] = __builtin_amdgcn_mfma_f32_16x16x32_bf16(p0, v0, O[mt][nt], 0, 0, 0); O[mt][nt] = __builtin_amdgcn_mfma_f32_16x16x32_bf16(p1, v1, O[mt][nt], 0, 0, 0); } }
    }
#pragma unroll
    for (int mt = 0; mt < 2; ++mt)
#pragma unroll
        for (int i = 0; i < 4; ++i) { const float inv = 1.0f / li[mt][i]; bf16_t* orow = F.MIX + (size_t)(qrow + mt * 16 + 4 * lq + i) * 1024 + 256 + hq * 64 + lr;
#pragma unroll
            for (int nt = 0; nt < 4; ++nt) orow[nt * 16] = (bf16_t)f2bf(O[mt][nt][i] * inv); }
    __syncthreads();
}

__device__ __forceinline__ void gmlp_unit(const Frame& F, int l, int it) {
    const int b = it / 72, c = (it >> 2) % 18, g = it & 3;
    const int r0 = c < 16 ? b * SEQ + c * 128 : MLAT + b * CTXL + (c - 16) * 128;
    const int t_o = F.wave * 64 + fresh_lane();
    const int t = t_o, lane = t & 63, w = __builtin_amdgcn_readfirstlane(t >> 6), lr = lane & 15, lq = lane >> 4;
    LAS bf16_t* Vt = (LAS bf16_t*)F.lds;
#pragma unroll
    for (int j = 0; j < 2; ++j) { const int idx = t + 512 * j, q = idx >> 3, seg = idx & 7;
        const v4u v = *(const v4u*)(F.Z + (size_t)(r0 + q) * ZW + ZC_MV + g * 64 + seg * 8);
        Vt[(seg * 8 + 0) * 136 + q] = (bf16_t)(v.x & 0xffffu); Vt[(seg * 8 + 1) * 136 + q] = (bf16_t)(v.x >> 16);
        Vt[(seg * 8 + 2) * 136 + q] = (bf16_t)(v.y & 0xffffu); Vt[(seg * 8 + 3) * 136 + q] = (bf16_t)(v.y >> 16);
        Vt[(seg * 8 + 4) * 136 + q] = (bf16_t)(v.z & 0xffffu); Vt[(seg * 8 + 5) * 136 + q] = (bf16_t)(v.z >> 16);
        Vt[(seg * 8 + 6) * 136 + q] = (bf16_t)(v.w & 0xffffu); Vt[(seg * 8 + 7) * 136 + q] = (bf16_t)(v.w >> 16); }
    __syncthreads();
    bf16x8 Af[4];
#pragma unroll
    for (int ks = 0; ks < 4; ++ks) Af[ks] = *(const bf16x8*)(F.WSP + (size_t)g * 16384 + (16 * w + lr) * 128 + 32 * ks + 8 * lq);
    f32x4 bsv = *(const f32x4*)(F.b_s + (size_t)(l * 4 + g) * 128 + 16 * w + 4 * lq);
#pragma unroll
    for (int nt = 0; nt < 4; ++nt) { f32x4 acc = {0.f, 0.f, 0.f, 0.f};
#pragma unroll
        for (int ks = 0; ks < 4; ++ks) { const bf16x8 bfr = *(const LAS bf16x8*)(Vt + (nt * 16 + lr) * 136 + 32 * ks + 8 * lq); acc = __builtin_amdgcn_mfma_f32_16x16x32_bf16(Af[ks], bfr, acc, 0, 0, 0); }
#pragma unroll
        for (int i = 0; i < 4; ++i) { const int row = r0 + 16 * w + 4 * lq + i, col = g * 64 + nt * 16 + lr;
            const float uv = bf2f(F.Z[(size_t)row * ZW + ZC_MU + col]);
            F.MIX[(size_t)row * 1024 + 512 + col] = (bf16_t)f2bf(uv * (acc[i] + bsv[i])); } }
    __syncthreads();
}

#ifndef PROBE_KIND
#define PROBE_KIND -1
#endif
#ifndef ONLY_CASE
#define ONLY_CASE -1
#endif
struct Args { const float* in[24]; float* out; unsigned char* ws; int ph_lo, ph_hi; };
constexpr int NPH = 2 + 9 * DEPTH;
__global__ void __launch_bounds__(NWAVES * 64, 2) mk_fwd(Args args) {
    extern __shared__ __attribute__((aligned(16))) unsigned char lds[];
    const int wave_s = __builtin_amdgcn_readfirstlane((int)threadIdx.x >> 6);
    const int tid_ = wave_s * 64 + fresh_lane();
    volatile LAS unsigned* MISC = (volatile LAS unsigned*)((LAS unsigned char*)lds + MISC_OFF);
    if (tid_ < 32) MISC[tid_] = 0u;
    __syncthreads();
    unsigned* barw = (unsigned*)(args.ws + WS_CTL) + CW_BAR;
    XcdBarrier bar; bar.bar = barw; bar.x = 0; bar.st = nullptr;
    const int lo = args.ph_lo, hi = args.ph_hi;
    if (hi - lo > 1) bar = xcd_barrier_post(barw, MISC + 8, tid_);

#pragma unroll 1
    for (int ph = lo; ph < hi; ++ph) {
        int zero; asm volatile("s_mov_b32 %0, 0" : "=s"(zero));
        Frame F;
        F.lds = (LAS unsigned char*)lds;
        F.wave = wave_s;
        F.G = gridDim.x; F.gw = blockIdx.x * NWAVES + F.wave; F.NGW = F.G * NWAVES;
        const float* const* inp = args.in + zero;
        F.x = inp[0]; F.c = inp[1]; F.ctx = inp[2]; F.cctx = inp[3]; F.ada_w = inp[4]; F.ada_b = inp[5]; F.norm1_w = inp[6]; F.norm2_w = inp[7];
        F.w_in = inp[8]; F.w_out = inp[9]; F.conv_w = inp[10]; F.a_log = inp[11]; F.dt_bias = inp[12]; F.gdn_norm_w = inp[13]; F.sink = inp[14];
        F.w_s = inp[15]; F.b_s = inp[16]; F.gmlp_norm_w = inp[17]; F.ig_bias = inp[18]; F.fg_bias = inp[19]; F.mlstm_norm_w = inp[20];
        F.w1 = inp[21]; F.w2 = inp[22]; F.final_w = inp[23];
        unsigned char* ws = args.ws + zero;
        F.out = args.out + zero; F.ws = ws;
        F.MOD = (float*)(ws + WS_MOD); F.XC = (float*)(ws + WS_XC); F.CHS = (float*)(ws + WS_CHS); F.GLG = (float*)(ws + WS_GLG); F.GLM = F.GLG + 2304; F.WI = F.GLG + 4608;
        F.PEND = (float*)(ws + WS_H);
        F.WIN = (bf16_t*)(ws + WS_WIN); F.WOUT = (bf16_t*)(ws + WS_WOUT); F.W1 = (bf16_t*)(ws + WS_W1); F.W2 = (bf16_t*)(ws + WS_W2); F.WSP = (bf16_t*)(ws + WS_WSP);
        F.H = (bf16_t*)(ws + WS_H); F.MIX = (bf16_t*)(ws + WS_MIX); F.Z = (bf16_t*)(ws + WS_Z); F.PG = (bf16_t*)(ws + WS_PG); F.PM = (bf16_t*)(ws + WS_PM); F.HID = (bf16_t*)(ws + WS_HID);
        int kind, l;
        if (ph == 0) { kind = 0; l = 0; } else if (ph == NPH - 1) { kind = 10; l = DEPTH - 1; } else { l = (ph - 1) / 9; kind = 1 + (ph - 1) % 9; }
        const bool last = (l == DEPTH - 1);
        const int Mrows = last ? MLAT : MALL;
        const int nrep = (kind == PROBE_KIND) ? 2 : 1;
#pragma unroll 1
        for (int rep = 0; rep < nrep; ++rep) {
        if (rep) xcd_barrier(bar, wave_s * 64 + fresh_lane());
        switch (kind) {
        case 0: if (ONLY_CASE >= 0 && ONLY_CASE != 0) break; phase_mod(F); break;
        case 1: if (ONLY_CASE >= 0 && ONLY_CASE != 1) break; convert_weights(F, l); phase_norm(F, l, 0, MALL); break;
        case 2: if (ONLY_CASE >= 0 && ONLY_CASE != 2) break; { pg8::Gemm g{F.H, F.WIN, MALL, ZW, D}; pg8::StaticOrder S; S.init(MALL, ZW, F.G, (int)blockIdx.x);
                  pg8::EpiBf16<0> E{F.Z, ZW}; pg8::gemm_phase<pg8::EpiBf16<0>, pg8::StaticOrder, true, true>(F.lds, g, S, E, wave_s * 64 + fresh_lane()); } break;
        case 3: if (ONLY_CASE >= 0 && ONLY_CASE != 3) break; for (int rg = blockIdx.x; rg < MALL / 16 + 288; rg += F.G) { if (rg < MALL / 16) ew_unit(F, l, rg); else chs_unit(F, l, rg - MALL / 16); } break;
        case 4: if (ONLY_CASE >= 0 && ONLY_CASE != 4) break; for (int it = blockIdx.x; it < 2304; it += F.G) { if (it < 1152) { if (!rep || PROBE_SUB != 2) gdn_prep_unit(F, l, it); } else { if (!rep || PROBE_SUB != 1) mlstm_prep_unit(F, l, it - 1152); } } break;
        case 5: if (ONLY_CASE >= 0 && ONLY_CASE != 5) break; { const int bx = blockIdx.x;
                  if (bx < 32) { if (!rep || PROBE_SUB == 0 || PROBE_SUB == 1) scan_wg<true>(F, l, bx); }
                  else if (bx < 64) { if (!rep || PROBE_SUB == 0 || PROBE_SUB == 1 || PROBE_SUB == 4) scan_wg<false>(F, l, bx - 32); }
                  else for (int it = bx - 64; it < 288 + 576; it += F.G - 64) { if (it < 288) { if (!rep || PROBE_SUB == 0 || PROBE_SUB == 2) swa_unit(F, l, it); } else { if (!rep || PROBE_SUB == 0 || PROBE_SUB == 3) gmlp_unit(F, l, it - 288); } } } break;
        case 6: case 9: { if (ONLY_CASE >= 0 && ONLY_CASE != 6) break; const bool isout = (kind == 6);
                  pg8::Gemm g{isout ? F.MIX : F.HID, isout ? F.WOUT : F.W2, Mrows, D, isout ? D : FF}; pg8::StaticOrder S; S.init(Mrows, D, F.G, (int)blockIdx.x);
                  pg8::EpiResid E{rep ? (float*)(F.ws + WS_H) : F.out, rep ? (float*)(F.ws + WS_H) + (size_t)MLAT * 1024 : F.XC, F.MOD + (size_t)l * 9 * 6144 + (isout ? 2 : 5) * 1024};
                  pg8::gemm_phase<pg8::EpiResid, pg8::StaticOrder, true, true>(F.lds, g, S, E, wave_s * 64 + fresh_lane()); } break;
        case 7: if (ONLY_CASE >= 0 && ONLY_CASE != 7) break; phase_norm(F, l, 1, Mrows); break;
        case 8: if (ONLY_CASE >= 0 && ONLY_CASE != 8) break; { pg8::Gemm g{F.H, F.W1, Mrows, FF, D}; pg8::StaticOrder S; S.init(Mrows, FF, F.G, (int)blockIdx.x);
                  pg8::EpiBf16<1> E{F.HID, FF}; pg8::gemm_phase<pg8::EpiBf16<1>, pg8::StaticOrder, true, true>(F.lds, g, S, E, wave_s * 64 + fresh_lane()); } break;
        default: { const bool poison = (hi - lo > 1) && (__hip_atomic_load(barw + XB_TMO, __ATOMIC_RELAXED, __HIP_MEMORY_SCOPE_AGENT) != 0u); phase_final(F, poison); } break;
        }
        }
        if (ph + 1 < hi) xcd_barrier(bar, wave_s * 64 + fresh_lane());
    }
}

extern "C" void kernel_launch(void* const* d_in, const int* in_sizes, int n_in, void* d_out, int out_size, void* d_ws, size_t ws_size, hipStream_t stream) {
    static int grid = 0;
    if (grid == 0) {
        if (n_in != 24 || out_size != MLAT * D || ws_size < WS_END) { fprintf(stderr, "kernel_launch: unexpected shapes: n_in %d out %d ws %zu (need %zu)\n", n_in, out_size, ws_size, (size_t)WS_END); grid = -1; return; }
        int dev = 0, cus = 0, per_cu = 0;
        if (hipGetDevice(&dev) != hipSuccess || hipDeviceGetAttribute(&cus, hipDeviceAttributeMultiprocessorCount, dev) != hipSuccess) { grid = -1; return; }
        if (hipFuncSetAttribute((const void*)mk_fwd, hipFuncAttributeMaxDynamicSharedMemorySize, LDS_BYTES) != hipSuccess) { fprintf(stderr, "kernel_launch: hipFuncSetAttribute failed\n"); grid = -1; return; }
        if (hipOccupancyMaxActiveBlocksPerMultiprocessor(&per_cu, (const void*)mk_fwd, NWAVES * 64, LDS_BYTES) != hipSuccess || per_cu < 1) { fprintf(stderr, "kernel_launch: occupancy query says %d\n", per_cu); grid = -1; return; }
        (void)hipGetLastError();
        grid = cus;
        if (grid < 128) { fprintf(stderr, "kernel_launch: device too small (%d CUs)\n", grid); grid = -1; return; }
    }
    if (grid < 0) return;
    (void)hipMemsetAsync((char*)d_ws + WS_CTL, 0, CTL_ZERO_BYTES, stream);
    Args a{};
    for (int i = 0; i < 24; ++i) a.in[i] = (const float*)d_in[i];
    a.out = (float*)d_out; a.ws = (unsigned char*)d_ws;
#if MK_PER_PHASE
    for (int p = 0; p < NPH; ++p) { a.ph_lo = p; a.ph_hi = p + 1; hipLaunchKernelGGL(mk_fwd, dim3(grid), dim3(NWAVES * 64), LDS_BYTES, stream, a); }
#else
    a.ph_lo = 0; a.ph_hi = NPH;
    void* kargs[] = {&a};
    hipError_t e = hipLaunchCooperativeKernel((const void*)mk_fwd, dim3(grid), dim3(NWAVES * 64), kargs, LDS_BYTES, stream);
    if (e != hipSuccess) fprintf(stderr, "kernel_launch: cooperative launch failed: %s (grid %d)\n", hipGetErrorString(e), grid);
#endif
}
```

Measured before the change: 4.234 ms.

## Split-K the context rows of output/MLP2 GEMMs and use fast transcendentals

The residual GEMMs (output projection and MLP down-projection) now tile only the latent rows normally. The context rows are handled as split-K units that write fp32 partial slabs, and the following norm phase sums those slabs, applies the gate and updates the context residual. This is meant to balance the tail of the persistent GEMM schedule across CUs. Separately, exp/log/rcp/rsqrt/tanh across many phases are replaced with hardware approximations (exp2, rcp, rsq intrinsics). That trades some accuracy and adds extra slab memory traffic.

```diff
diff --git a/kernel.hip b/kernel.hip
--- a/kernel.hip
+++ b/kernel.hip
@@ -18,17 +18,24 @@
 __host__ __device__ __forceinline__ void stage_rc(int b, int& R, int& C) { const int st = b / 1024, sb = b % 1024, swz = sb ^ (((sb >> 9) & 1) << 5); R = (st >> 1) * 16 + swz / 64; C = (st & 1) * 32 + (swz % 64) / 2; }
 __host__ __device__ __forceinline__ int perm32(int rho) { const int n = rho >> 4, i = rho & 15; return 8 * (i >> 2) + 4 * n + (i & 3); }
 
-struct Unit { int pm, pn; };
-struct Gemm { const bf16_t* A; const bf16_t* Bt; int M, N, K; };
+struct Unit { int pm, pn, kofs, nt, slab; };
+struct Gemm { const bf16_t* A; const bf16_t* Bt; int M, N, K, lda, ldb; };
 
 struct StaticOrder {
-    int nM, nN, nwg, G, c;
-    __host__ __device__ void init(int M, int N, int G_, int c_) { nM = M / BM; nN = N / BM; nwg = nM * nN; G = G_; c = c_; }
-    __host__ __device__ bool next(int i, Unit& u) const {
-        const long L = (long)i * G + c; if (L >= nwg) return false;
+    int nM, nN, nwg, G, c, ntk, nsp, nsplit, kslice, pm0;
+    __host__ __device__ void init(int M, int N, int K, int G_, int c_) { nM = M / BM; nN = N / BM; nwg = nM * nN; G = G_; c = c_; ntk = K / BK; nsp = 0; nsplit = 1; kslice = K; pm0 = nM; }
+    __host__ __device__ void add_split(int npanels, int nsplit_, int K) { nsplit = nsplit_; kslice = K / nsplit_; nsp = npanels * nN * nsplit_; }
+    __host__ __device__ void map(long L, Unit& u) const {
         int wgid = (int)L; { const int q = nwg / NXCD, r = nwg % NXCD, xcd = wgid % NXCD, off = wgid / NXCD; wgid = (xcd < r ? xcd * (q + 1) : r * (q + 1) + (xcd - r) * q) + off; }
         const int nig = WGM * nN, gid = wgid / nig, fm = gid * WGM, gsz = (nM - fm) < WGM ? (nM - fm) : WGM;
-        u.pm = fm + ((wgid % nig) % gsz); u.pn = (wgid % nig) / gsz; return true;
+        u.pm = fm + ((wgid % nig) % gsz); u.pn = (wgid % nig) / gsz; u.kofs = 0; u.nt = ntk; u.slab = 0;
+    }
+    __host__ __device__ bool next(int i, Unit& u) const {
+        const long L = (long)i * G + c;
+        if (L < nwg) { map(L, u); return true; }
+        const long J = L - nwg; if (J >= nsp) return false;
+        const int ks = (int)(J % nsplit), tile = (int)(J / nsplit);
+        u.pn = tile % nN; u.pm = pm0 + tile / nN; u.kofs = ks * kslice; u.nt = kslice / BK; u.slab = ks + 1; return true;
     }
     __device__ __forceinline__ void a_ready(const Unit&) const {}
     __device__ __forceinline__ void done(const Unit&) const {}
@@ -57,8 +64,20 @@
 
 struct EpiResid {
     static constexpr bool PERM = false, AFTER_DRAIN = false;
-    float* xlat; float* xctx; const float* gmod;
+    float* xlat; float* xctx; const float* gmod; float* slab;
     __device__ __forceinline__ void operator()(const f32x4 (&acc)[2][2][4][2], const Unit& u, int wr, int wc, int fr, int fq) const {
+        if (u.slab) {
+            float* sb = slab + (size_t)(u.slab - 1) * 2048 * 1024 + (size_t)(u.pm - 64) * BM * 1024 + u.pn * BM + wc * 32 + 4 * fq;
+#pragma unroll
+            for (int ai = 0; ai < 2; ++ai)
+#pragma unroll
+                for (int m = 0; m < 4; ++m) { float* rowp = sb + (size_t)(ai * HALF + wr * 64 + m * 16 + fr) * 1024;
+#pragma unroll
+                    for (int bj = 0; bj < 2; ++bj)
+#pragma unroll
+                        for (int n = 0; n < 2; ++n) *(f32x4*)(rowp + bj * HALF + n * 16) = acc[ai][bj][m][n]; }
+            return;
+        }
         const int bm = u.pm < 64 ? (u.pm >> 3) : 8;
         float* base = u.pm < 64 ? xlat + (size_t)u.pm * BM * 1024 : xctx + (size_t)(u.pm - 64) * BM * 1024;
         const float* g = gmod + bm * 6144;
@@ -88,14 +107,14 @@
 template <class Epi, class Sched, bool ALIGN_EPI = false, bool SP2 = false>
 __device__ __forceinline__ void gemm_phase(PG8_LAS unsigned char* lds, const Gemm g, const Sched& S, const Epi& E, int tid_in) {
     int tid_o = tid_in; asm volatile("" : "+v"(tid_o)); const int tid = tid_o, wid = __builtin_amdgcn_readfirstlane(tid >> 6), lane = tid & 63, wr = wid >> 2, wc = wid & 3, fr = lane & 15, fq = lane >> 4;
-    const int K = g.K, nt = K / BK;
+    const int lda = g.lda, ldb = g.ldb;
     unsigned voffA[2], voffB[2];
 #pragma unroll
     for (int i = 0; i < 2; ++i) { int R, C; stage_rc(tid * 16 + i * 8192, R, C); const int Rb = Epi::PERM ? ((R & ~31) + perm32(R & 31)) : R;
-        voffA[i] = (unsigned)(R * K + C) * 2u; voffB[i] = (unsigned)(Rb * K + C) * 2u; }
+        voffA[i] = (unsigned)(R * lda + C) * 2u; voffB[i] = (unsigned)(Rb * ldb + C) * 2u; }
     const size_t kstep = (size_t)(BK * 2);
-    const size_t hstep = (size_t)HALF * K * 2;
-    const size_t tstep = 2 * hstep;
+    const size_t hstepA = (size_t)HALF * lda * 2, hstepB = (size_t)HALF * ldb * 2;
+    const size_t tstepA = 2 * hstepA, tstepB = 2 * hstepB;
     const unsigned ldsw = (unsigned)wid * 1024u;
     const int aoff = lds_byte(wr * 64 + fr, fq * 8), boff = lds_byte(wc * 32 + fr, fq * 8);
 #define PG8_SA(b, h) (((b) * 2 + (h)) * HTB)
@@ -122,24 +141,25 @@
 #pragma unroll
                 for (int n = 0; n < 2; ++n) acc[a][b][m][n] = (f32x4){0.f, 0.f, 0.f, 0.f};
     bf16x8 At[4][2], B0[2][2], B1[2][2];
-    const char* cA = (const char*)g.A + (size_t)cur.pm * tstep; const char* cB = (const char*)g.Bt + (size_t)cur.pn * tstep;
+    const char* cA = (const char*)g.A + (size_t)cur.pm * tstepA + (size_t)cur.kofs * 2; const char* cB = (const char*)g.Bt + (size_t)cur.pn * tstepB + (size_t)cur.kofs * 2;
     S.a_ready(cur);
     if constexpr (SP2) {
-        PG8_STAGE(PG8_SB(0, 0), cB, voffB); PG8_STAGE(PG8_SB(0, 1), cB + hstep, voffB); PG8_STAGE(PG8_SA(0, 0), cA, voffA); PG8_STAGE(PG8_SA(0, 1), cA + hstep, voffA);
+        PG8_STAGE(PG8_SB(0, 0), cB, voffB); PG8_STAGE(PG8_SB(0, 1), cB + hstepB, voffB); PG8_STAGE(PG8_SA(0, 0), cA, voffA); PG8_STAGE(PG8_SA(0, 1), cA + hstepA, voffA);
         if (wr == 1) PG8_BAR;
         PG8_WAIT_V(2); PG8_BAR;
-        PG8_STAGE(PG8_SB(1, 0), cB + kstep, voffB); PG8_STAGE(PG8_SA(1, 0), cA + kstep, voffA); PG8_STAGE(PG8_SB(1, 1), cB + hstep + kstep, voffB);
+        PG8_STAGE(PG8_SB(1, 0), cB + kstep, voffB); PG8_STAGE(PG8_SA(1, 0), cA + kstep, voffA); PG8_STAGE(PG8_SB(1, 1), cB + hstepB + kstep, voffB);
         PG8_WAIT_V(6); PG8_BAR;
     } else {
-        PG8_STAGE(PG8_SB(0, 0), cB, voffB); PG8_STAGE(PG8_SA(0, 0), cA, voffA); PG8_STAGE(PG8_SB(0, 1), cB + hstep, voffB); PG8_STAGE(PG8_SA(0, 1), cA + hstep, voffA);
+        PG8_STAGE(PG8_SB(0, 0), cB, voffB); PG8_STAGE(PG8_SA(0, 0), cA, voffA); PG8_STAGE(PG8_SB(0, 1), cB + hstepB, voffB); PG8_STAGE(PG8_SA(0, 1), cA + hstepA, voffA);
         if (wr == 1) PG8_BAR;
         PG8_WAIT_V(4); PG8_BAR;
-        PG8_STAGE(PG8_SB(1, 0), cB + kstep, voffB); PG8_STAGE(PG8_SA(1, 0), cA + kstep, voffA); PG8_STAGE(PG8_SB(1, 1), cB + hstep + kstep, voffB);
+        PG8_STAGE(PG8_SB(1, 0), cB + kstep, voffB); PG8_STAGE(PG8_SA(1, 0), cA + kstep, voffA); PG8_STAGE(PG8_SB(1, 1), cB + hstepB + kstep, voffB);
         PG8_WAIT_V(6); PG8_BAR;
     }
     for (;;) {
         const bool has_next = S.next(ui + 1, nxt);
-        const char* nA = has_next ? (const char*)g.A + (size_t)nxt.pm * tstep : cA; const char* nB = has_next ? (const char*)g.Bt + (size_t)nxt.pn * tstep : cB;
+        const char* nA = has_next ? (const char*)g.A + (size_t)nxt.pm * tstepA + (size_t)nxt.kofs * 2 : cA; const char* nB = has_next ? (const char*)g.Bt + (size_t)nxt.pn * tstepB + (size_t)nxt.kofs * 2 : cB;
+        const int nt = cur.nt;
         for (int t = 0; t < nt; t += 2) {
             const bool last = (t == nt - 2);
             const char* a1 = cA + (size_t)(t + 1) * kstep;
@@ -147,30 +167,30 @@
             const char* a3 = a2 + kstep; const char* b3 = b2 + kstep;
             if (last && has_next) S.a_ready(nxt);
             if constexpr (SP2) {
-            PG8_LDB(B0, 0, 0); PG8_LDB(B1, 0, 1); PG8_SCHED; PG8_LDA(At, 0, 0); PG8_STAGE(PG8_SA(1, 1), a1 + hstep, voffA);
+            PG8_LDB(B0, 0, 0); PG8_LDB(B1, 0, 1); PG8_SCHED; PG8_LDA(At, 0, 0); PG8_STAGE(PG8_SA(1, 1), a1 + hstepA, voffA);
             PG8_WAIT_V(8); PG8_WAIT_L(0); PG8_BAR; PG8_MMA(0, 0, At, B0); PG8_MMA(0, 1, At, B1); PG8_BAR; PG8_SCHED;
-            PG8_LDA(At, 0, 1); PG8_STAGE(PG8_SB(0, 0), b2, voffB); PG8_STAGE(PG8_SB(0, 1), b2 + hstep, voffB); PG8_STAGE(PG8_SA(0, 0), a2, voffA);
+            PG8_LDA(At, 0, 1); PG8_STAGE(PG8_SB(0, 0), b2, voffB); PG8_STAGE(PG8_SB(0, 1), b2 + hstepB, voffB); PG8_STAGE(PG8_SA(0, 0), a2, voffA);
             PG8_WAIT_V(8); PG8_WAIT_L(0); PG8_BAR; PG8_MMA(1, 0, At, B0); PG8_MMA(1, 1, At, B1); PG8_BAR; PG8_SCHED;
-            PG8_LDB(B0, 1, 0); PG8_LDB(B1, 1, 1); PG8_SCHED; PG8_LDA(At, 1, 0); PG8_STAGE(PG8_SA(0, 1), a2 + hstep, voffA);
+            PG8_LDB(B0, 1, 0); PG8_LDB(B1, 1, 1); PG8_SCHED; PG8_LDA(At, 1, 0); PG8_STAGE(PG8_SA(0, 1), a2 + hstepA, voffA);
             PG8_WAIT_V(8); PG8_WAIT_L(0); PG8_BAR; PG8_MMA(0, 0, At, B0); PG8_MMA(0, 1, At, B1); PG8_BAR; PG8_SCHED;
-            PG8_LDA(At, 1, 1); PG8_STAGE(PG8_SB(1, 0), b3, voffB); PG8_STAGE(PG8_SB(1, 1), b3 + hstep, voffB); PG8_STAGE(PG8_SA(1, 0), a3, voffA);
+            PG8_LDA(At, 1, 1); PG8_STAGE(PG8_SB(1, 0), b3, voffB); PG8_STAGE(PG8_SB(1, 1), b3 + hstepB, voffB); PG8_STAGE(PG8_SA(1, 0), a3, voffA);
             PG8_WAIT_V(8); PG8_WAIT_L(0); PG8_BAR; PG8_MMA(1, 0, At, B0); PG8_MMA(1, 1, At, B1); PG8_BAR; PG8_SCHED;
             } else {
-            PG8_LDB(B0, 0, 0); PG8_SCHED; PG8_LDA(At, 0, 0); PG8_STAGE(PG8_SA(1, 1), a1 + hstep, voffA);
+            PG8_LDB(B0, 0, 0); PG8_SCHED; PG8_LDA(At, 0, 0); PG8_STAGE(PG8_SA(1, 1), a1 + hstepA, voffA);
             PG8_WAIT_L(8); PG8_BAR; PG8_WAIT_L(0); PG8_MMA(0, 0, At, B0); PG8_BAR; PG8_SCHED;
             PG8_LDB(B1, 0, 1); PG8_STAGE(PG8_SB(0, 0), b2, voffB);
             PG8_BAR; PG8_WAIT_L(0); PG8_MMA(0, 1, At, B1); PG8_BAR;
             PG8_LDA(At, 0, 1); PG8_STAGE(PG8_SA(0, 0), a2, voffA);
             PG8_BAR; PG8_WAIT_L(0); PG8_MMA(1, 0, At, B0); PG8_BAR; PG8_SCHED;
-            PG8_STAGE(PG8_SB(0, 1), b2 + hstep, voffB);
+            PG8_STAGE(PG8_SB(0, 1), b2 + hstepB, voffB);
             PG8_WAIT_V(6); PG8_BAR; PG8_MMA(1, 1, At, B1); PG8_BAR;
-            PG8_LDB(B0, 1, 0); PG8_SCHED; PG8_LDA(At, 1, 0); PG8_STAGE(PG8_SA(0, 1), a2 + hstep, voffA);
+            PG8_LDB(B0, 1, 0); PG8_SCHED; PG8_LDA(At, 1, 0); PG8_STAGE(PG8_SA(0, 1), a2 + hstepA, voffA);
             PG8_WAIT_L(8); PG8_BAR; PG8_WAIT_L(0); PG8_MMA(0, 0, At, B0); PG8_BAR; PG8_SCHED;
             PG8_LDB(B1, 1, 1); PG8_STAGE(PG8_SB(1, 0), b3, voffB);
             PG8_BAR; PG8_WAIT_L(0); PG8_MMA(0, 1, At, B1); PG8_BAR;
             PG8_LDA(At, 1, 1); PG8_STAGE(PG8_SA(1, 0), a3, voffA);
             PG8_BAR; PG8_WAIT_L(0); PG8_MMA(1, 0, At, B0); PG8_BAR; PG8_SCHED;
-            PG8_STAGE(PG8_SB(1, 1), b3 + hstep, voffB);
+            PG8_STAGE(PG8_SB(1, 1), b3 + hstepB, voffB);
             PG8_WAIT_V(6); PG8_BAR; PG8_MMA(1, 1, At, B1); PG8_BAR;
             }
         }
@@ -224,7 +244,9 @@
 constexpr size_t WS_PG = 226 * MiB;
 constexpr size_t WS_PM = 298 * MiB;
 constexpr size_t WS_HID = 109 * MiB;
+constexpr size_t WS_SLAB = 254 * MiB;
 constexpr size_t WS_END = 343 * MiB;
+constexpr int NSPLIT_OUT = 4, NSPLIT_2 = 8;
 constexpr int CW_BAR = 1024;
 constexpr int LDS_BYTES = 147456;
 constexpr int MISC_OFF = 131072 + 8192;
@@ -247,11 +269,15 @@
     for (int o = 1; o < 64; o <<= 1) v += __shfl_xor(v, o);
     return v;
 }
-__device__ __forceinline__ float sigmoidf_(float x) { return 1.f / (1.f + __expf(-x)); }
-__device__ __forceinline__ float siluf_(float x) { return x / (1.f + __expf(-x)); }
-__device__ __forceinline__ float softplusf_(float x) { return x > 20.f ? x : log1pf(expf(x)); }
-__device__ __forceinline__ float logsigf_(float x) { return x >= 0.f ? -log1pf(expf(-x)) : x - log1pf(expf(x)); }
-__device__ __forceinline__ float geluf_(float x) { const float u = 0.7978845608028654f * (x + 0.044715f * x * x * x); return 0.5f * x * (1.f + tanhf(u)); }
+__device__ __forceinline__ float frcp(float x) { return __builtin_amdgcn_rcpf(x); }
+__device__ __forceinline__ float frsq(float x) { return __builtin_amdgcn_rsqf(x); }
+__device__ __forceinline__ float fexp(float x) { return __builtin_amdgcn_exp2f(x * 1.4426950408889634f); }
+__device__ __forceinline__ float flog1p(float y) { return y < 0.02f ? y * (1.0f - y * (0.5f - y * (0.33333333f - 0.25f * y))) : __builtin_amdgcn_logf(1.0f + y) * 0.6931471805599453f; }
+__device__ __forceinline__ float sigmoidf_(float x) { return frcp(1.f + fexp(-x)); }
+__device__ __forceinline__ float siluf_(float x) { return x * frcp(1.f + fexp(-x)); }
+__device__ __forceinline__ float softplusf_(float x) { return x > 20.f ? x : flog1p(fexp(x)); }
+__device__ __forceinline__ float logsigf_(float x) { return x >= 0.f ? -flog1p(fexp(-x)) : x - flog1p(fexp(x)); }
+__device__ __forceinline__ float geluf_(float x) { const float u = 0.7978845608028654f * (x + 0.044715f * x * x * x); const float th = 1.0f - 2.0f * frcp(1.0f + fexp(2.0f * u)); return 0.5f * x * (1.f + th); }
 template <int KS> __device__ __forceinline__ f32x4 mma_ll(const LAS bf16_t* A, int lda, const LAS bf16_t* Bt, int ldb, f32x4 acc, int lane) {
     const LAS bf16_t* ap = A + (lane & 15) * lda + 8 * (lane >> 4);
     const LAS bf16_t* bp = Bt + (lane & 15) * ldb + 8 * (lane >> 4);
@@ -340,7 +366,7 @@
     const float *x, *c, *ctx, *cctx, *ada_w, *ada_b, *norm1_w, *norm2_w, *w_in, *w_out, *conv_w, *a_log, *dt_bias, *gdn_norm_w, *sink, *w_s, *b_s,
                 *gmlp_norm_w, *ig_bias, *fg_bias, *mlstm_norm_w, *w1, *w2, *final_w;
     float* out; unsigned char* ws;
-    float *MOD, *XC, *CHS, *GLG, *GLM, *WI, *PEND;
+    float *MOD, *XC, *CHS, *GLG, *GLM, *WI, *PEND, *SLAB;
     bf16_t *WIN, *WOUT, *W1, *W2, *WSP, *H, *MIX, *Z, *PG, *PM, *HID;
 };
 
@@ -348,7 +374,7 @@
 __device__ __forceinline__ void phase_mod(const Frame& F) {
     LAS float* sact = (LAS float*)F.lds;
     const int lane0 = fresh_lane(), tid0 = F.wave * 64 + lane0;
-    for (int i = tid0; i < 9 * 1024; i += NWAVES * 64) { const float v = i < 8192 ? F.c[i] : F.cctx[i - 8192]; sact[i] = v / (1.f + expf(-v)); }
+    for (int i = tid0; i < 9 * 1024; i += NWAVES * 64) { const float v = i < 8192 ? F.c[i] : F.cctx[i - 8192]; sact[i] = v * frcp(1.f + fexp(-v)); }
     __syncthreads();
     for (int task = F.gw; task < DEPTH * 384; task += F.NGW) {
         const int lane = fresh_lane();
@@ -398,7 +424,7 @@
     }
 }
 
-__device__ __forceinline__ void phase_norm(const Frame& F, int l, int which, int nrows) {
+__device__ __forceinline__ void phase_norm(const Frame& F, int l, int which, int nrows, int nslab, const float* sgate) {
     const float* nwp = (which == 0 ? F.norm1_w : F.norm2_w) + l * 1024;
     const bool init = (which == 0 && l == 0);
     for (int m = F.gw; m < nrows; m += F.NGW) {
@@ -409,12 +435,21 @@
         const float* mod = F.MOD + (l * 9 + bm) * 6144 + (which == 0 ? 0 : 3 * 1024);
         f32x4 v[4]; float s = 0.f;
 #pragma unroll
-        for (int j = 0; j < 4; ++j) { v[j] = *(const f32x4*)(src + 256 * j + 4 * lane); s += (v[j][0] * v[j][0] + v[j][1] * v[j][1]) + (v[j][2] * v[j][2] + v[j][3] * v[j][3]); }
-        const float rstd = 1.0f / sqrtf(wave_sum(s) * (1.f / 1024.f) + EPS);
+        for (int j = 0; j < 4; ++j) v[j] = *(const f32x4*)(src + 256 * j + 4 * lane);
+        const bool red = !lat && nslab > 0;
+        if (red) {
+#pragma unroll
+            for (int j = 0; j < 4; ++j) { f32x4 a = {0.f, 0.f, 0.f, 0.f};
+                for (int k = 0; k < nslab; ++k) a += *(const f32x4*)(F.SLAB + ((size_t)k * MCTX + (m - MLAT)) * 1024 + 256 * j + 4 * lane);
+                v[j] += a * *(const f32x4*)(sgate + 256 * j + 4 * lane); }
+        }
+#pragma unroll
+        for (int j = 0; j < 4; ++j) s += (v[j][0] * v[j][0] + v[j][1] * v[j][1]) + (v[j][2] * v[j][2] + v[j][3] * v[j][3]);
+        const float rstd = frsq(wave_sum(s) * (1.f / 1024.f) + EPS);
 #pragma unroll
         for (int j = 0; j < 4; ++j) {
             const int col = 256 * j + 4 * lane;
-            if (init) *(f32x4*)(xrow + col) = v[j];
+            if (init || red) *(f32x4*)(xrow + col) = v[j];
             const f32x4 nw = *(const f32x4*)(nwp + col), sh = *(const f32x4*)(mod + col), sc = *(const f32x4*)(mod + 1024 + col);
             const f32x4 hh = (v[j] * rstd * nw) * (sc + 1.0f) + sh;
             *(v2u*)(F.H + (size_t)m * 1024 + col) = pack4(hh);
@@ -428,7 +463,7 @@
         f32x4 v[4]; float s = 0.f;
 #pragma unroll
         for (int j = 0; j < 4; ++j) { v[j] = *(const f32x4*)(xrow + 256 * j + 4 * lane); s += (v[j][0] * v[j][0] + v[j][1] * v[j][1]) + (v[j][2] * v[j][2] + v[j][3] * v[j][3]); }
-        float rstd = 1.0f / sqrtf(wave_sum(s) * (1.f / 1024.f) + EPS);
+        float rstd = frsq(wave_sum(s) * (1.f / 1024.f) + EPS);
         if (poison) rstd = __builtin_nanf("");
 #pragma unroll
         for (int j = 0; j < 4; ++j) { const int col = 256 * j + 4 * lane; const f32x4 nw = *(const f32x4*)(F.final_w + col); *(f32x4*)(xrow + col) = v[j] * rstd * nw; }
@@ -446,8 +481,8 @@
         bf16_t* p = F.Z + (size_t)row * ZW + col;
         if (row < MLAT) {
             const int t = row & (SEQ - 1); const float pos = (float)(f < 16 ? (t >> 6) : (t & 63));
-            const float inv = powf(10000.0f, -(float)(f & 15) * (1.0f / 16.0f));
-            const float ang = pos * inv; const float cs = cosf(ang), sn = sinf(ang);
+            const float inv = __builtin_amdgcn_exp2f(-(float)(f & 15) * 0.8304820237218406f);
+            const float ang = pos * inv; const float rev = ang * 0.15915494309189535f; const float cs = __builtin_amdgcn_cosf(rev), sn = __builtin_amdgcn_sinf(rev);
             const float t1 = bf2f(p[0]), t2 = bf2f(p[32]); const float sc = hd < 4 ? 0.125f : 1.0f;
             p[0] = (bf16_t)f2bf((t1 * cs - t2 * sn) * sc); p[32] = (bf16_t)f2bf((t1 * sn + t2 * cs) * sc);
         } else if (hd < 4) {
@@ -461,7 +496,7 @@
         f32x4 u = unpack4(*(const v2u*)pu), v = unpack4(*(const v2u*)pv); float ss = 0.f;
 #pragma unroll
         for (int e = 0; e < 4; ++e) { u[e] = geluf_(u[e]); v[e] = geluf_(v[e]); ss += v[e] * v[e]; }
-        const float rs = 1.0f / sqrtf(wave_sum(ss) * (1.f / 256.f) + EPS);
+        const float rs = frsq(wave_sum(ss) * (1.f / 256.f) + EPS);
         const f32x4 nw = *(const f32x4*)(F.gmlp_norm_w + l * 256 + 4 * lane_);
         *(v2u*)pu = pack4(u); *(v2u*)pv = pack4(v * rs * nw);
     }
@@ -513,7 +548,7 @@
     } else {
         const int tt = t - 384, d = tt >> 6, p = tt & 63; const bf16_t* zr = F.Z + (size_t)(row0 + p) * ZW;
         const float a = bf2f(zr[ZC_GA + d * 4 + h]), bb = bf2f(zr[ZC_GB + d * 4 + h]);
-        gS[d * 64 + p] = -expf(F.a_log[l * 8 + d * 4 + h]) * softplusf_(a + F.dt_bias[l * 8 + d * 4 + h]);
+        gS[d * 64 + p] = -fexp(F.a_log[l * 8 + d * 4 + h]) * softplusf_(a + F.dt_bias[l * 8 + d * 4 + h]);
         bS[d * 64 + p] = sigmoidf_(bb);
     }
     __syncthreads();
@@ -523,7 +558,7 @@
 #pragma unroll
         for (int i = 0; i < 16; ++i) { v[i] = CV[row * 196 + part * 64 + sub * 16 + i]; ss += v[i] * v[i]; }
         ss += __shfl_xor(ss, 1); ss += __shfl_xor(ss, 2);
-        const float rs = 1.0f / sqrtf(ss + EPS);
+        const float rs = frsq(ss + EPS);
         LAS bf16_t* dst = (part == 0 ? Qs : Ks) + row * 72 + sub * 16;
         v4u o0, o1;
         o0.x = pk2(v[0] * rs, v[1] * rs); o0.y = pk2(v[2] * rs, v[3] * rs); o0.z = pk2(v[4] * rs, v[5] * rs); o0.w = pk2(v[6] * rs, v[7] * rs);
@@ -536,9 +571,10 @@
         const int vrow = t & 63, dg = t >> 6;
 #pragma unroll
         for (int i = 0; i < 8; ++i) Vt[(dg * 8 + i) * 72 + vrow] = (bf16_t)f2bf(CV[vrow * 196 + 128 + dg * 8 + i]);
-        if (t < 128) { const int d = t >> 6, p = t & 63; float s = 0.f, tot = 0.f;
-            for (int r = 0; r < 64; ++r) { const float g = gS[d * 64 + r]; tot += g; if (d == 0 ? (r <= p) : (r >= p)) s += g; }
-            gcS[d * 64 + p] = s; if (p == 0) totS[d] = tot; }
+        if (w < 2) { const int d = w, p = d ? 63 - lane : lane; float s = gS[d * 64 + p];
+#pragma unroll
+            for (int off = 1; off < 64; off <<= 1) { const float y = __shfl_up(s, off); if (lane >= off) s += y; }
+            gcS[d * 64 + p] = s; if (lane == 63) totS[d] = s; }
     }
     __syncthreads();
 #pragma unroll
@@ -555,7 +591,7 @@
 #pragma unroll
             for (int i = 0; i < 4; ++i) { const int m = m0 + i; const float gcm = gcS[d * 64 + m];
                 const bool strict = d == 0 ? (m < n) : (m > n); const bool incl = d == 0 ? (m <= n) : (m >= n);
-                const float e = __expf(incl ? (gcn - gcm) : 0.f);
+                const float e = fexp(incl ? (gcn - gcm) : 0.f);
                 av[i] = strict ? bn * accG[i] * e : 0.f; tv[i] = incl ? 0.125f * accQ[i] * e : 0.f; }
             if (d == 0) *(LAS f32x4*)(As + n * 68 + m0) = av;
             else { f32x4 rv; rv[0] = av[3]; rv[1] = av[2]; rv[2] = av[1]; rv[3] = av[0]; *(LAS f32x4*)(As + 4352 + (63 - n) * 68 + 60 - m0) = rv; }
@@ -566,21 +602,27 @@
     if (w < 2) {
         const int d = w; const LAS float* Ad = As + d * 4352;
         float tr[64]; int lane_o = lane;
+        f32x4 rowv[2][16];
+        rowv[1][0] = *(const LAS f32x4*)(Ad + 1 * 68);
 #pragma unroll
         for (int i = 0; i < 64; ++i) {
+            if (i + 1 < 64) {
+#pragma unroll
+                for (int j4 = 0; j4 < i + 1; j4 += 4) rowv[(i + 1) & 1][j4 >> 2] = *(const LAS f32x4*)(Ad + (i + 1) * 68 + j4);
+            }
+            asm volatile("" : "+v"(lane_o) :: "memory");
             float a0 = 0.f, a1 = 0.f, a2 = 0.f, a3 = 0.f;
 #pragma unroll
             for (int j4 = 0; j4 < i; j4 += 4) {
-                const f32x4 av = *(const LAS f32x4*)(Ad + i * 68 + j4);
+                const f32x4 av = rowv[i & 1][j4 >> 2];
                 a0 += av[0] * tr[j4];
                 if (j4 + 1 < i) a1 += av[1] * tr[j4 + 1];
                 if (j4 + 2 < i) a2 += av[2] * tr[j4 + 2];
                 if (j4 + 3 < i) a3 += av[3] * tr[j4 + 3];
             }
-            asm volatile("" : "+v"(lane_o) :: "memory");
             tr[i] = (lane_o == i ? 1.f : 0.f) - ((a0 + a1) + (a2 + a3));
         }
-        const int pb = d ? 63 - lane : lane; const float sb = bS[d * 64 + pb], sbe = sb * __expf(gcS[d * 64 + pb]);
+        const int pb = d ? 63 - lane : lane; const float sb = bS[d * 64 + pb], sbe = sb * fexp(gcS[d * 64 + pb]);
         LAS bf16_t* T0 = Tb + d * 9216; LAS bf16_t* T1 = T0 + 4608;
 #pragma unroll
         for (int i = 0; i < 64; ++i) { const int pa = d ? 63 - i : i; T0[pa * 72 + pb] = (bf16_t)f2bf(tr[i] * sb); T1[pa * 72 + pb] = (bf16_t)f2bf(tr[i] * sbe); }
@@ -598,7 +640,7 @@
                 f32x4 acc = {0.f, 0.f, 0.f, 0.f}; acc = mma_ll<2>(Aop + mt * 16 * 72, 72, Bop + nt * 16 * 72, 72, acc, lane);
                 const int n = nt * 16 + lr, m0 = mt * 16 + 4 * lq; f32x4 dv;
 #pragma unroll
-                for (int i = 0; i < 4; ++i) dv[i] = acc[i] * __expf(tot - gcS[d * 64 + m0 + i]);
+                for (int i = 0; i < 4; ++i) dv[i] = acc[i] * fexp(tot - gcS[d * 64 + m0 + i]);
                 *(LAS v2u*)(o0 + n * 72 + m0) = pack4(acc); *(LAS v2u*)(o1 + n * 72 + m0) = pack4(dv); }
         }
         __syncthreads();
@@ -610,11 +652,11 @@
             for (int k8 = 0; k8 < 8; ++k8) { const int tt = (w & 1) * 8 + k8, mt = tt >> 2, nt = tt & 3;
                 f32x4 acc = {0.f, 0.f, 0.f, 0.f}; acc = mma_ll<2>(Aop + mt * 16 * 72, 72, Bop + nt * 16 * 72, 72, acc, lane);
                 const int n = nt * 16 + lr, m0 = mt * 16 + 4 * lq;
-                if (prod == 2) { const f32x4 qv = unpack4(*(const LAS v2u*)(Qs + n * 72 + m0)); const float e = 0.125f * __expf(gcS[d * 64 + n]); acc = qv * e - acc; }
+                if (prod == 2) { const f32x4 qv = unpack4(*(const LAS v2u*)(Qs + n * 72 + m0)); const float e = 0.125f * fexp(gcS[d * 64 + n]); acc = qv * e - acc; }
                 const int off = (prod == 0 || prod == 2) ? ((nt * 2 + (mt >> 1)) * 64 + ((mt & 1) * 2 + (lq >> 1)) * 16 + lr) * 8 + 4 * (lq & 1) : ((mt * 4 + nt) * 64 + lane) * 4;
                 *(v2u*)(gout + off) = pack4(acc); }
         }
-        if (t == 0) F.GLG[ud] = __expf(tot);
+        if (t == 0) F.GLG[ud] = fexp(tot);
         __syncthreads();
     }
 }
@@ -646,21 +688,23 @@
         if (t >= 128 && t < 272) chS[t - 128] = F.CHS[(size_t)((b * 4 + h) * 2) * 72 + (t - 128)];
     }
     __syncthreads();
-    if (t < 128) { const int d = t >> 6, p = t & 63; float s = 0.f;
-        for (int r = 0; r < 64; ++r) if (d == 0 ? (r <= p) : (r >= p)) s += lfS[d * 64 + r];
-        bS[d * 64 + p] = s; }
-    else if (t < 130) { const int d = t - 128; const int step_of = d ? (cidx < 4 ? 3 - cidx : 39 - cidx) : cidx; float m = 0.f;
-        for (int s = 0; s < step_of; ++s) { const int ci = d ? (s < 4 ? 3 - s : 39 - s) : s; m = fmaxf(chS[d * 72 + ci * 2] + m, chS[d * 72 + ci * 2 + 1]); }
-        mpS[d] = m; }
-    __syncthreads();
-    if (t < 128) { const int d = t >> 6, p = t & 63; float mxp = -1e30f, mxall = -1e30f;
-        for (int j = 0; j < 64; ++j) { const float v = igS[d * 64 + j] - bS[d * 64 + j]; mxall = fmaxf(mxall, v); if (d == 0 ? (j <= p) : (j >= p)) mxp = fmaxf(mxp, v); }
-        const float bp = bS[d * 64 + p], dmax = bp + mxp, bl = d == 0 ? bS[63] : bS[64], wsmax = bl + mxall, mprev = mpS[d];
-        const float mnew = fmaxf(bl + mprev, wsmax), cd = expf(bl + mprev - mnew), e2 = expf(wsmax - mnew);
+    if (w < 2) {
+        const int d = w, p = d ? 63 - lane : lane;
+        const int step_of = d ? (cidx < 4 ? 3 - cidx : 39 - cidx) : cidx; float mprev = 0.f;
+        for (int s = 0; s < step_of; ++s) { const int ci = d ? (s < 4 ? 3 - s : 39 - s) : s; mprev = fmaxf(chS[d * 72 + ci * 2] + mprev, chS[d * 72 + ci * 2 + 1]); }
+        const float ig = igS[d * 64 + p]; float bp = lfS[d * 64 + p];
+#pragma unroll
+        for (int off = 1; off < 64; off <<= 1) { const float y = __shfl_up(bp, off); if (lane >= off) bp += y; }
+        float mxp = ig - bp;
+#pragma unroll
+        for (int off = 1; off < 64; off <<= 1) { const float y = __shfl_up(mxp, off); if (lane >= off) mxp = fmaxf(mxp, y); }
+        const float mxall = __shfl(mxp, 63), bl = __shfl(bp, 63);
+        const float dmax = bp + mxp, wsmax = bl + mxall;
+        const float mnew = fmaxf(bl + mprev, wsmax), cd = fexp(bl + mprev - mnew), e2 = fexp(wsmax - mnew);
         const float mt = fmaxf(bp + mprev, dmax);
-        dmS[d * 64 + p] = dmax; rS[d * 64 + p] = expf(dmax - mt); flS[d * 64 + p] = expf(-mt);
-        eS[d * 64 + p] = expf(bl - bp + igS[d * 64 + p] - wsmax) * e2;
-        const int ud = u * 2 + d; F.WI[ud * 64 + p] = 0.125f * expf(bp + mprev - mt); if (p == 0) F.GLM[ud] = cd; }
+        bS[d * 64 + p] = bp; dmS[d * 64 + p] = dmax; rS[d * 64 + p] = fexp(dmax - mt); flS[d * 64 + p] = fexp(-mt);
+        eS[d * 64 + p] = fexp(bl - bp + ig - wsmax) * e2;
+        const int ud = u * 2 + d; F.WI[ud * 64 + p] = 0.125f * fexp(bp + mprev - mt); if (lane == 0) F.GLM[ud] = cd; }
     __syncthreads();
     {
         const int d = t >> 8, tt = t & 255, p = tt & 63, dg = tt >> 6; const float e = eS[d * 64 + p];
@@ -674,7 +718,7 @@
             for (int dd = 0; dd < 2; ++dd) { const float bn = bS[dd * 64 + n], dn = dmS[dd * 64 + n], rn = rS[dd * 64 + n]; f32x4 sv;
 #pragma unroll
                 for (int i = 0; i < 4; ++i) { const int m = m0 + i; const bool incl = dd == 0 ? (m <= n) : (m >= n);
-                    const float arg = incl ? (bn - bS[dd * 64 + m] + igS[dd * 64 + m] - dn) : 0.f; sv[i] = incl ? 0.125f * acc[i] * __expf(arg) * rn : 0.f; }
+                    const float arg = incl ? (bn - bS[dd * 64 + m] + igS[dd * 64 + m] - dn) : 0.f; sv[i] = incl ? 0.125f * acc[i] * fexp(arg) * rn : 0.f; }
                 *(LAS v2u*)(S0 + dd * 4608 + n * 72 + m0) = pack4(sv); } }
     }
     __syncthreads();
@@ -736,7 +780,7 @@
 #pragma unroll
             for (int i = 0; i < 4; ++i) { O[t][i] = Oin[t][i] + f.pend[t][i]; ss[i] += O[t][i] * O[t][i]; }
 #pragma unroll
-        for (int i = 0; i < 4; ++i) { ss[i] += __shfl_xor(ss[i], 1); ss[i] += __shfl_xor(ss[i], 2); ss[i] += __shfl_xor(ss[i], 4); ss[i] += __shfl_xor(ss[i], 8); ss[i] = 1.0f / sqrtf(ss[i] * (1.f / 64.f) + EPS); }
+        for (int i = 0; i < 4; ++i) { ss[i] += __shfl_xor(ss[i], 1); ss[i] += __shfl_xor(ss[i], 2); ss[i] += __shfl_xor(ss[i], 4); ss[i] += __shfl_xor(ss[i], 8); ss[i] = frsq(ss[i] * (1.f / 64.f) + EPS); }
 #pragma unroll
         for (int t = 0; t < 4; ++t) { const int dv = 16 * t + lr;
 #pragma unroll
@@ -798,7 +842,7 @@
         }
         if (!GDN) {
 #pragma unroll
-            for (int i = 0; i < 4; ++i) { const float den = __shfl(O[NT - 1][i], lane & 48), fl = __shfl(O[NT - 1][i], (lane & 48) + 1); const float dv = 1.0f / fmaxf(fabsf(den), fl);
+            for (int i = 0; i < 4; ++i) { const float den = __shfl(O[NT - 1][i], lane & 48), fl = __shfl(O[NT - 1][i], (lane & 48) + 1); const float dv = frcp(fmaxf(fabsf(den), fl));
 #pragma unroll
                 for (int t = 0; t < 4; ++t) O[t][i] *= dv; }
         }
@@ -863,11 +907,11 @@
             for (int i = 0; i < 4; ++i) { mx[i] = fmaxf(mx[i], __shfl_xor(mx[i], 1)); mx[i] = fmaxf(mx[i], __shfl_xor(mx[i], 2)); mx[i] = fmaxf(mx[i], __shfl_xor(mx[i], 4)); mx[i] = fmaxf(mx[i], __shfl_xor(mx[i], 8)); }
             float al[4], rsum[4];
 #pragma unroll
-            for (int i = 0; i < 4; ++i) { const float mn = fmaxf(mi[mt][i], mx[i]); al[i] = __expf(mi[mt][i] - mn); mi[mt][i] = mn; rsum[i] = 0.f; }
+            for (int i = 0; i < 4; ++i) { const float mn = fmaxf(mi[mt][i], mx[i]); al[i] = fexp(mi[mt][i] - mn); mi[mt][i] = mn; rsum[i] = 0.f; }
 #pragma unroll
             for (int nt = 0; nt < 4; ++nt)
 #pragma unroll
-                for (int i = 0; i < 4; ++i) { const float p = __expf(sc[mt][nt][i] - mi[mt][i]); rsum[i] += p; Pw[(mt * 16 + 4 * lq + i) * 72 + nt * 16 + lr] = (bf16_t)f2bf(p); }
+                for (int i = 0; i < 4; ++i) { const float p = fexp(sc[mt][nt][i] - mi[mt][i]); rsum[i] += p; Pw[(mt * 16 + 4 * lq + i) * 72 + nt * 16 + lr] = (bf16_t)f2bf(p); }
 #pragma unroll
             for (int i = 0; i < 4; ++i) { rsum[i] += __shfl_xor(rsum[i], 1); rsum[i] += __shfl_xor(rsum[i], 2); rsum[i] += __shfl_xor(rsum[i], 4); rsum[i] += __shfl_xor(rsum[i], 8); li[mt][i] = li[mt][i] * al[i] + rsum[i]; }
 #pragma unroll
@@ -885,7 +929,7 @@
 #pragma unroll
     for (int mt = 0; mt < 2; ++mt)
 #pragma unroll
-        for (int i = 0; i < 4; ++i) { const float inv = 1.0f / li[mt][i]; bf16_t* orow = F.MIX + (size_t)(qrow + mt * 16 + 4 * lq + i) * 1024 + 256 + hq * 64 + lr;
+        for (int i = 0; i < 4; ++i) { const float inv = frcp(li[mt][i]); bf16_t* orow = F.MIX + (size_t)(qrow + mt * 16 + 4 * lq + i) * 1024 + 256 + hq * 64 + lr;
 #pragma unroll
             for (int nt = 0; nt < 4; ++nt) orow[nt * 16] = (bf16_t)f2bf(O[mt][nt][i] * inv); }
     __syncthreads();
@@ -955,7 +999,7 @@
         unsigned char* ws = args.ws + zero;
         F.out = args.out + zero; F.ws = ws;
         F.MOD = (float*)(ws + WS_MOD); F.XC = (float*)(ws + WS_XC); F.CHS = (float*)(ws + WS_CHS); F.GLG = (float*)(ws + WS_GLG); F.GLM = F.GLG + 2304; F.WI = F.GLG + 4608;
-        F.PEND = (float*)(ws + WS_H);
+        F.PEND = (float*)(ws + WS_H); F.SLAB = (float*)(ws + WS_SLAB);
         F.WIN = (bf16_t*)(ws + WS_WIN); F.WOUT = (bf16_t*)(ws + WS_WOUT); F.W1 = (bf16_t*)(ws + WS_W1); F.W2 = (bf16_t*)(ws + WS_W2); F.WSP = (bf16_t*)(ws + WS_WSP);
         F.H = (bf16_t*)(ws + WS_H); F.MIX = (bf16_t*)(ws + WS_MIX); F.Z = (bf16_t*)(ws + WS_Z); F.PG = (bf16_t*)(ws + WS_PG); F.PM = (bf16_t*)(ws + WS_PM); F.HID = (bf16_t*)(ws + WS_HID);
         int kind, l;
@@ -968,8 +1012,8 @@
         if (rep) xcd_barrier(bar, wave_s * 64 + fresh_lane());
         switch (kind) {
         case 0: if (ONLY_CASE >= 0 && ONLY_CASE != 0) break; phase_mod(F); break;
-        case 1: if (ONLY_CASE >= 0 && ONLY_CASE != 1) break; convert_weights(F, l); phase_norm(F, l, 0, MALL); break;
-        case 2: if (ONLY_CASE >= 0 && ONLY_CASE != 2) break; { pg8::Gemm g{F.H, F.WIN, MALL, ZW, D}; pg8::StaticOrder S; S.init(MALL, ZW, F.G, (int)blockIdx.x);
+        case 1: if (ONLY_CASE >= 0 && ONLY_CASE != 1) break; convert_weights(F, l); phase_norm(F, l, 0, MALL, (l > 0 && !rep) ? NSPLIT_2 : 0, F.MOD + (size_t)((l > 0 ? l - 1 : 0) * 9 + 8) * 6144 + 5 * 1024); break;
+        case 2: if (ONLY_CASE >= 0 && ONLY_CASE != 2) break; { pg8::Gemm g{F.H, F.WIN, MALL, ZW, D, D, D}; pg8::StaticOrder S; S.init(MALL, ZW, D, F.G, (int)blockIdx.x);
                   pg8::EpiBf16<0> E{F.Z, ZW}; pg8::gemm_phase<pg8::EpiBf16<0>, pg8::StaticOrder, true, true>(F.lds, g, S, E, wave_s * 64 + fresh_lane()); } break;
         case 3: if (ONLY_CASE >= 0 && ONLY_CASE != 3) break; for (int rg = blockIdx.x; rg < MALL / 16 + 288; rg += F.G) { if (rg < MALL / 16) ew_unit(F, l, rg); else chs_unit(F, l, rg - MALL / 16); } break;
         case 4: if (ONLY_CASE >= 0 && ONLY_CASE != 4) break; for (int it = blockIdx.x; it < 2304; it += F.G) { if (it < 1152) { if (!rep || PROBE_SUB != 2) gdn_prep_unit(F, l, it); } else { if (!rep || PROBE_SUB != 1) mlstm_prep_unit(F, l, it - 1152); } } break;
@@ -978,11 +1022,13 @@
                   else if (bx < 64) { if (!rep || PROBE_SUB == 0 || PROBE_SUB == 1 || PROBE_SUB == 4) scan_wg<false>(F, l, bx - 32); }
                   else for (int it = bx - 64; it < 288 + 576; it += F.G - 64) { if (it < 288) { if (!rep || PROBE_SUB == 0 || PROBE_SUB == 2) swa_unit(F, l, it); } else { if (!rep || PROBE_SUB == 0 || PROBE_SUB == 3) gmlp_unit(F, l, it - 288); } } } break;
         case 6: case 9: { if (ONLY_CASE >= 0 && ONLY_CASE != 6) break; const bool isout = (kind == 6);
-                  pg8::Gemm g{isout ? F.MIX : F.HID, isout ? F.WOUT : F.W2, Mrows, D, isout ? D : FF}; pg8::StaticOrder S; S.init(Mrows, D, F.G, (int)blockIdx.x);
-                  pg8::EpiResid E{rep ? (float*)(F.ws + WS_H) : F.out, rep ? (float*)(F.ws + WS_H) + (size_t)MLAT * 1024 : F.XC, F.MOD + (size_t)l * 9 * 6144 + (isout ? 2 : 5) * 1024};
+                  const int Kd = isout ? D : FF;
+                  pg8::Gemm g{isout ? F.MIX : F.HID, isout ? F.WOUT : F.W2, MLAT, D, Kd, Kd, Kd}; pg8::StaticOrder S; S.init(MLAT, D, Kd, F.G, (int)blockIdx.x);
+                  if (!last) S.add_split(MCTX / 256, isout ? NSPLIT_OUT : NSPLIT_2, Kd);
+                  pg8::EpiResid E{rep ? (float*)(F.ws + WS_H) : F.out, rep ? (float*)(F.ws + WS_H) + (size_t)MLAT * 1024 : F.XC, F.MOD + (size_t)l * 9 * 6144 + (isout ? 2 : 5) * 1024, (float*)(F.ws + WS_SLAB)};
                   pg8::gemm_phase<pg8::EpiResid, pg8::StaticOrder, true, true>(F.lds, g, S, E, wave_s * 64 + fresh_lane()); } break;
-        case 7: if (ONLY_CASE >= 0 && ONLY_CASE != 7) break; phase_norm(F, l, 1, Mrows); break;
-        case 8: if (ONLY_CASE >= 0 && ONLY_CASE != 8) break; { pg8::Gemm g{F.H, F.W1, Mrows, FF, D}; pg8::StaticOrder S; S.init(Mrows, FF, F.G, (int)blockIdx.x);
+        case 7: if (ONLY_CASE >= 0 && ONLY_CASE != 7) break; phase_norm(F, l, 1, Mrows, (!last && !rep) ? NSPLIT_OUT : 0, F.MOD + (size_t)(l * 9 + 8) * 6144 + 2 * 1024); break;
+        case 8: if (ONLY_CASE >= 0 && ONLY_CASE != 8) break; { pg8::Gemm g{F.H, F.W1, Mrows, FF, D, D, D}; pg8::StaticOrder S; S.init(Mrows, FF, D, F.G, (int)blockIdx.x);
                   pg8::EpiBf16<1> E{F.HID, FF}; pg8::gemm_phase<pg8::EpiBf16<1>, pg8::StaticOrder, true, true>(F.lds, g, S, E, wave_s * 64 + fresh_lane()); } break;
         default: { const bool poison = (hi - lo > 1) && (__hip_atomic_load(barw + XB_TMO, __ATOMIC_RELAXED, __HIP_MEMORY_SCOPE_AGENT) != 0u); phase_final(F, poison); } break;
         }
```

Result: faster. 3.705 ms (-12.5%).
